# Kernel optimization log

Measured on AMD Instinct MI355X. Metric: run time of the kernel, lower is better.

Reference implementation:

```python
"""Conditioned hybrid decoder trunk: 4 layers of a causal hybrid stack.

Even layers: one combined input projection feeds two parallel head groups,
  A = LongNet-style dilated sliding-window attention, mixture of (window, dilation)
      pairs (128,1), (512,4), (2048,16), merged by softmax denominators, and
  B = Griffin RG-LRU recurrent branch (width-4 causal depthwise conv, block-diagonal
      gates, gated linear recurrence) multiplied by a GeLU gate branch.
  Outputs are concatenated and mapped by one output projection.
Odd layers: one combined input projection feeds
  C = sliding-window (128) grouped-query attention with learned per-head sinks,
      computed in banded 128-query blocks, and
  D = S5-style complex-diagonal MIMO state-space layer (ZOH, associative scan) + GLU.
  Outputs are concatenated and mapped by one output projection.
Every layer: RMSNorm pre-norm + adaLN shift/scale/gate from conditioning c for both the
mixer and the gated ConvFFN channel mixer (causal depthwise conv width 3). Final RMSNorm.

Inputs:  x (BATCH, SEQ, D_MODEL) f32, c (BATCH, D_MODEL) f32, positions (BATCH, SEQ) int32,
         plus all parameters (see setup_inputs).
Output:  (BATCH, SEQ, D_MODEL).
"""
import math
import jax, jax.numpy as jnp
from jax import lax

D_MODEL = 2048
BATCH = 4
SEQ = 2048
DEPTH = 4

N_EVEN = (DEPTH + 1) // 2
N_ODD = DEPTH // 2
BLOCK = 128
ROPE_THETA = 10000.0
NORM_EPS = 1e-6

A_HEAD_DIM = 128
A_HEADS = D_MODEL // 2 // A_HEAD_DIM
A_WIDTH = A_HEADS * A_HEAD_DIM
A_PATTERNS = ((128, 1), (512, 4), (2048, 16))
B_WIDTH = D_MODEL // 2
B_BLOCKS = 8
B_BLOCK_DIM = B_WIDTH // B_BLOCKS
B_CONV = 4
LRU_C = 8.0
EVEN_IN = 3 * A_WIDTH + 2 * B_WIDTH
EVEN_MIX = A_WIDTH + B_WIDTH

C_HEAD_DIM = 64
C_HEADS = D_MODEL // 2 // C_HEAD_DIM
C_KV_HEADS = C_HEADS // 8
C_GROUP = C_HEADS // C_KV_HEADS
C_WIDTH = C_HEADS * C_HEAD_DIM
C_KV_WIDTH = C_KV_HEADS * C_HEAD_DIM
C_WINDOW = 128
D_WIDTH = D_MODEL // 2
D_GROUP_DIM = 16
D_GROUPS = D_WIDTH // D_GROUP_DIM
D_STATE = 64
ODD_IN = C_WIDTH + 2 * C_KV_WIDTH + D_WIDTH
ODD_MIX = C_WIDTH + D_WIDTH

D_FF = ((8 * D_MODEL // 3 + 127) // 128) * 128
FFN_CONV = 3


F32 = jnp.float32


def rmsnorm(x, g):
    x32 = x.astype(F32)
    y = x32 * lax.rsqrt(jnp.mean(x32 * x32, axis=-1, keepdims=True) + NORM_EPS)
    return (y * g.astype(F32)).astype(x.dtype)


def modulate(h, shift, scale):
    return (h.astype(F32) * (1.0 + scale[:, None]) + shift[:, None]).astype(h.dtype)


def rope(x, positions):
    half = x.shape[-1] // 2
    inv = ROPE_THETA ** (-jnp.arange(half, dtype=F32) / half)
    ang = positions.astype(F32)[..., None] * inv
    cos, sin = jnp.cos(ang)[:, :, None, :], jnp.sin(ang)[:, :, None, :]
    x1, x2 = x[..., :half].astype(F32), x[..., half:].astype(F32)
    return jnp.concatenate([x1 * cos - x2 * sin, x2 * cos + x1 * sin], axis=-1)


def causal_dwconv(x, w, b):
    k, s = w.shape[0], x.shape[1]
    xp = jnp.pad(x, ((0, 0), (k - 1, 0), (0, 0)))
    out = b
    for i in range(k):
        out = out + w[i] * xp[:, i:i + s]
    return out


def linear_scan(a, b):
    def combine(l, r):
        al, bl = l
        ar, br = r
        return ar * al, ar * bl + br
    _, h = lax.associative_scan(combine, (a, b), axis=1)
    return h


def banded_window_attention(q, k, v, max_dist):
    '''Causal window softmax attention in banded query blocks.
    q: (N, R, L, Dh) (R query heads share one k/v head), k, v: (N, L, Dh).
    Query t attends keys t-max_dist .. t. Returns normalised output (N, R, L, Dh)
    and log-sum-exp of the scores (N, R, L).'''
    n, r, l, dh = q.shape
    blk = min(BLOCK, l)
    nb = l // blk
    pad = -(-max_dist // blk) * blk
    span = pad + blk
    kp = jnp.pad(k.astype(F32), ((0, 0), (pad, 0), (0, 0)))
    vp = jnp.pad(v.astype(F32), ((0, 0), (pad, 0), (0, 0)))
    idx = jnp.arange(nb)[:, None] * blk + jnp.arange(span)[None, :]
    kb, vb = kp[:, idx], vp[:, idx]
    qb = q.astype(F32).reshape(n, r, nb, blk, dh)
    s = jnp.einsum('nrbqd,nbkd->nrbqk', qb, kb) * (dh ** -0.5)
    qi = jnp.arange(blk)[:, None]
    kj = jnp.arange(span)[None, :]
    dist = qi + pad - kj
    kpos = jnp.arange(nb)[:, None, None] * blk + kj[None] - pad
    valid = (dist >= 0) & (dist <= max_dist) & (kpos >= 0)
    s = jnp.where(valid, s, -jnp.inf)
    m = jnp.max(s, axis=-1, keepdims=True)
    p = jnp.exp(s - m)
    den = jnp.sum(p, axis=-1)
    o = jnp.einsum('nrbqk,nbkd->nrbqd', p, vb) / den[..., None]
    lse = m[..., 0] + jnp.log(den)
    return o.reshape(n, r, l, dh), lse.reshape(n, r, l)


def dilated_window_attention(q, k, v):
    b, s, h, dh = q.shape
    outs, lses = [], []
    for window, dil in A_PATTERNS:
        l = s // dil
        def to_sub(t):
            return t.reshape(b, l, dil, h, dh).transpose(0, 2, 3, 1, 4).reshape(b * dil * h, l, dh)
        o, lse = banded_window_attention(to_sub(q)[:, None], to_sub(k), to_sub(v), window // dil)
        outs.append(o.reshape(b, dil, h, l, dh).transpose(0, 3, 1, 2, 4).reshape(b, s, h, dh))
        lses.append(lse.reshape(b, dil, h, l).transpose(0, 3, 1, 2).reshape(b, s, h))
    w = jax.nn.softmax(jnp.stack(lses, axis=0), axis=0)
    return jnp.einsum('pbsh,pbshd->bshd', w, jnp.stack(outs, axis=0))


def rg_lru(xb, conv_w, conv_b, ga_w, ga_b, gx_w, gx_b, lam):
    b, s, _ = xb.shape
    xc = causal_dwconv(xb.astype(F32), conv_w.astype(F32), conv_b.astype(F32))
    xh = xc.reshape(b, s, B_BLOCKS, B_BLOCK_DIM)
    r = jax.nn.sigmoid(jnp.einsum('bshi,hij->bshj', xh, ga_w.astype(F32)).reshape(b, s, B_WIDTH) + ga_b.astype(F32))
    i = jax.nn.sigmoid(jnp.einsum('bshi,hij->bshj', xh, gx_w.astype(F32)).reshape(b, s, B_WIDTH) + gx_b.astype(F32))
    log_a = -LRU_C * r * jax.nn.softplus(-lam.astype(F32))
    a = jnp.exp(log_a)
    mult = jnp.sqrt(-jnp.expm1(2.0 * log_a))
    return linear_scan(a, mult * (i * xc))


def sink_window_attention(q, k, v, sinks):
    b, s, _, dh = q.shape
    qg = q.reshape(b, s, C_KV_HEADS, C_GROUP, dh).transpose(0, 2, 3, 1, 4).reshape(b * C_KV_HEADS, C_GROUP, s, dh)
    kg = k.transpose(0, 2, 1, 3).reshape(b * C_KV_HEADS, s, dh)
    vg = v.transpose(0, 2, 1, 3).reshape(b * C_KV_HEADS, s, dh)
    o, lse = banded_window_attention(qg, kg, vg, C_WINDOW - 1)
    sink = sinks.astype(F32).reshape(1, C_KV_HEADS, C_GROUP, 1)
    keep = jax.nn.sigmoid(lse.reshape(b, C_KV_HEADS, C_GROUP, s) - sink)
    o = o.reshape(b, C_KV_HEADS, C_GROUP, s, dh) * keep[..., None]
    return o.transpose(0, 3, 1, 2, 4).reshape(b, s, C_WIDTH)


def s5_ssm(u, a_re, a_im, b_re, b_im, c_re, c_im, d_skip, log_dt, glu_w, glu_b):
    b, s, _ = u.shape
    u32 = u.astype(F32).reshape(b, s, D_GROUPS, D_GROUP_DIM)
    lam = lax.complex(a_re.astype(F32), a_im.astype(F32))
    dt = jnp.exp(log_dt.astype(F32))[:, None]
    a_bar = jnp.exp(lam * dt)
    b_mat = lax.complex(b_re.astype(F32), b_im.astype(F32))
    b_bar = ((a_bar - 1.0) / lam)[..., None] * b_mat
    bu = jnp.einsum('bsgc,gpc->bsgp', u32.astype(jnp.complex64), b_bar)
    state = linear_scan(jnp.broadcast_to(a_bar, bu.shape), bu)
    c_mat = lax.complex(c_re.astype(F32), c_im.astype(F32))
    y = jnp.einsum('bsgp,gcp->bsgc', state, c_mat).real + d_skip.astype(F32).reshape(D_GROUPS, D_GROUP_DIM) * u32
    z = jax.nn.gelu(y.reshape(b, s, D_WIDTH))
    return z * jax.nn.sigmoid(z @ glu_w.astype(F32) + glu_b.astype(F32))


def even_mixer(h, positions, w_in, conv_w, conv_b, ga_w, ga_b, gx_w, gx_b, lam, w_out):
    b, s, _ = h.shape
    proj = h @ w_in
    q, k, v, xb, yb = jnp.split(proj, [A_WIDTH, 2 * A_WIDTH, 3 * A_WIDTH, 3 * A_WIDTH + B_WIDTH], axis=-1)
    q = rope(q.reshape(b, s, A_HEADS, A_HEAD_DIM), positions)
    k = rope(k.reshape(b, s, A_HEADS, A_HEAD_DIM), positions)
    attn = dilated_window_attention(q, k, v.reshape(b, s, A_HEADS, A_HEAD_DIM)).reshape(b, s, A_WIDTH)
    lru = rg_lru(xb, conv_w, conv_b, ga_w, ga_b, gx_w, gx_b, lam) * jax.nn.gelu(yb.astype(F32))
    return jnp.concatenate([attn, lru], axis=-1).astype(h.dtype) @ w_out


def odd_mixer(h, positions, w_in, sinks, a_re, a_im, b_re, b_im, c_re, c_im, d_skip, log_dt, glu_w, glu_b, w_out):
    b, s, _ = h.shape
    proj = h @ w_in
    q, k, v, u = jnp.split(proj, [C_WIDTH, C_WIDTH + C_KV_WIDTH, C_WIDTH + 2 * C_KV_WIDTH], axis=-1)
    q = rope(q.reshape(b, s, C_HEADS, C_HEAD_DIM), positions)
    k = rope(k.reshape(b, s, C_KV_HEADS, C_HEAD_DIM), positions)
    attn = sink_window_attention(q, k, v.reshape(b, s, C_KV_HEADS, C_HEAD_DIM), sinks)
    ssm = s5_ssm(u, a_re, a_im, b_re, b_im, c_re, c_im, d_skip, log_dt, glu_w, glu_b)
    return jnp.concatenate([attn, ssm], axis=-1).astype(h.dtype) @ w_out


def conv_ffn(h, w_in, conv_w, conv_b, w_out):
    u = causal_dwconv((h @ w_in).astype(F32), conv_w.astype(F32), conv_b.astype(F32))
    g, v = jnp.split(u, 2, axis=-1)
    return (jax.nn.gelu(g) * v).astype(h.dtype) @ w_out


def setup_inputs(seed: int = 0) -> dict:
    key = jax.random.key(seed)
    ks = iter(jax.random.split(key, 48))

    def nrm(shape, scale):
        return scale * jax.random.normal(next(ks), shape, F32)

    def unif(shape, lo, hi):
        return jax.random.uniform(next(ks), shape, F32, lo, hi)

    x = nrm((BATCH, SEQ, D_MODEL), 1.0)
    c = nrm((BATCH, D_MODEL), 1.0)
    positions = (jax.random.randint(next(ks), (BATCH, 1), 0, 1024, dtype=jnp.int32)
                 + jnp.arange(SEQ, dtype=jnp.int32)[None, :])
    gate_offset = jnp.repeat(jnp.array([0.0, 0.0, 1.0, 0.0, 0.0, 1.0], F32), D_MODEL)
    ada_w = nrm((DEPTH, D_MODEL, 6 * D_MODEL), 0.1 * D_MODEL ** -0.5)
    ada_b = nrm((DEPTH, 6 * D_MODEL), 0.02) + gate_offset
    norm_mix = 1.0 + nrm((DEPTH, D_MODEL), 0.05)
    norm_ffn = 1.0 + nrm((DEPTH, D_MODEL), 0.05)
    norm_final = 1.0 + nrm((D_MODEL,), 0.05)

    ev_w_in = nrm((N_EVEN, D_MODEL, EVEN_IN), D_MODEL ** -0.5)
    ev_conv_w = nrm((N_EVEN, B_CONV, B_WIDTH), B_CONV ** -0.5)
    ev_conv_b = nrm((N_EVEN, B_WIDTH), 0.02)
    ev_gate_a_w = nrm((N_EVEN, B_BLOCKS, B_BLOCK_DIM, B_BLOCK_DIM), B_BLOCK_DIM ** -0.5)
    ev_gate_a_b = nrm((N_EVEN, B_WIDTH), 0.02)
    ev_gate_x_w = nrm((N_EVEN, B_BLOCKS, B_BLOCK_DIM, B_BLOCK_DIM), B_BLOCK_DIM ** -0.5)
    ev_gate_x_b = nrm((N_EVEN, B_WIDTH), 0.02)
    a_pow_c = unif((N_EVEN, B_WIDTH), 0.9, 0.999)
    a_base = a_pow_c ** (1.0 / LRU_C)
    ev_lambda = jnp.log(a_base) - jnp.log1p(-a_base)
    ev_w_out = nrm((N_EVEN, EVEN_MIX, D_MODEL), EVEN_MIX ** -0.5)

    od_w_in = nrm((N_ODD, D_MODEL, ODD_IN), D_MODEL ** -0.5)
    od_sinks = 3.0 + nrm((N_ODD, C_HEADS), 1.0)
    od_a_re = -0.5 + nrm((N_ODD, D_GROUPS, D_STATE), 0.01)
    od_a_im = math.pi * jnp.arange(D_STATE, dtype=F32) + nrm((N_ODD, D_GROUPS, D_STATE), 0.01)
    od_b_re = nrm((N_ODD, D_GROUPS, D_STATE, D_GROUP_DIM), (2.0 * D_GROUP_DIM) ** -0.5)
    od_b_im = nrm((N_ODD, D_GROUPS, D_STATE, D_GROUP_DIM), (2.0 * D_GROUP_DIM) ** -0.5)
    od_c_re = nrm((N_ODD, D_GROUPS, D_GROUP_DIM, D_STATE), (2.0 * D_STATE) ** -0.5)
    od_c_im = nrm((N_ODD, D_GROUPS, D_GROUP_DIM, D_STATE), (2.0 * D_STATE) ** -0.5)
    od_d = nrm((N_ODD, D_WIDTH), 0.5)
    od_log_dt = unif((N_ODD, D_GROUPS), math.log(1e-3), math.log(1e-1))
    od_glu_w = nrm((N_ODD, D_WIDTH, D_WIDTH), D_WIDTH ** -0.5)
    od_glu_b = nrm((N_ODD, D_WIDTH), 0.02)
    od_w_out = nrm((N_ODD, ODD_MIX, D_MODEL), ODD_MIX ** -0.5)

    ffn_w_in = nrm((DEPTH, D_MODEL, 2 * D_FF), D_MODEL ** -0.5)
    ffn_conv_w = nrm((DEPTH, FFN_CONV, 2 * D_FF), FFN_CONV ** -0.5)
    ffn_conv_b = nrm((DEPTH, 2 * D_FF), 0.02)
    ffn_w_out = nrm((DEPTH, D_FF, D_MODEL), D_FF ** -0.5)

    return {'x': x, 'c': c, 'positions': positions,
            'ada_w': ada_w, 'ada_b': ada_b, 'norm_mix': norm_mix, 'norm_ffn': norm_ffn, 'norm_final': norm_final,
            'ev_w_in': ev_w_in, 'ev_conv_w': ev_conv_w, 'ev_conv_b': ev_conv_b,
            'ev_gate_a_w': ev_gate_a_w, 'ev_gate_a_b': ev_gate_a_b, 'ev_gate_x_w': ev_gate_x_w, 'ev_gate_x_b': ev_gate_x_b,
            'ev_lambda': ev_lambda, 'ev_w_out': ev_w_out,
            'od_w_in': od_w_in, 'od_sinks': od_sinks, 'od_a_re': od_a_re, 'od_a_im': od_a_im,
            'od_b_re': od_b_re, 'od_b_im': od_b_im, 'od_c_re': od_c_re, 'od_c_im': od_c_im,
            'od_d': od_d, 'od_log_dt': od_log_dt, 'od_glu_w': od_glu_w, 'od_glu_b': od_glu_b, 'od_w_out': od_w_out,
            'ffn_w_in': ffn_w_in, 'ffn_conv_w': ffn_conv_w, 'ffn_conv_b': ffn_conv_b, 'ffn_w_out': ffn_w_out}


def reference(x, c, positions, ada_w, ada_b, norm_mix, norm_ffn, norm_final,
              ev_w_in, ev_conv_w, ev_conv_b, ev_gate_a_w, ev_gate_a_b, ev_gate_x_w, ev_gate_x_b, ev_lambda, ev_w_out,
              od_w_in, od_sinks, od_a_re, od_a_im, od_b_re, od_b_im, od_c_re, od_c_im, od_d, od_log_dt,
              od_glu_w, od_glu_b, od_w_out,
              ffn_w_in, ffn_conv_w, ffn_conv_b, ffn_w_out):
    cond = jax.nn.silu(c.astype(F32))
    for layer in range(DEPTH):
        mod = cond @ ada_w[layer].astype(F32) + ada_b[layer].astype(F32)
        sh1, sc1, g1, sh2, sc2, g2 = jnp.split(mod, 6, axis=-1)
        h = modulate(rmsnorm(x, norm_mix[layer]), sh1, sc1)
        if layer % 2 == 0:
            e = layer // 2
            y = even_mixer(h, positions, ev_w_in[e], ev_conv_w[e], ev_conv_b[e], ev_gate_a_w[e], ev_gate_a_b[e],
                           ev_gate_x_w[e], ev_gate_x_b[e], ev_lambda[e], ev_w_out[e])
        else:
            o = layer // 2
            y = odd_mixer(h, positions, od_w_in[o], od_sinks[o], od_a_re[o], od_a_im[o], od_b_re[o], od_b_im[o],
                          od_c_re[o], od_c_im[o], od_d[o], od_log_dt[o], od_glu_w[o], od_glu_b[o], od_w_out[o])
        x = x + (g1[:, None] * y.astype(F32)).astype(x.dtype)
        h = modulate(rmsnorm(x, norm_ffn[layer]), sh2, sc2)
        f = conv_ffn(h, ffn_w_in[layer], ffn_conv_w[layer], ffn_conv_b[layer], ffn_w_out[layer])
        x = x + (g2[:, None] * f.astype(F32)).astype(x.dtype)
    return rmsnorm(x, norm_final)
```

## Files before the change

kernel.hip:

```cpp
#include <hip/hip_runtime.h>
#include <cstdio>
#include <cstdint>
namespace pg8 {
#define PG8_LAS __attribute__((address_space(3)))
typedef unsigned short bf16_t;
typedef short bf16x8 __attribute__((ext_vector_type(8)));
typedef float f32x4 __attribute__((ext_vector_type(4)));
typedef unsigned u32x4 __attribute__((ext_vector_type(4)));
typedef unsigned u32x2 __attribute__((ext_vector_type(2)));
constexpr int BM = 256, BK = 64, HALF = 128, HTB = HALF * BK * 2  , STAGE_BYTES = 8 * HTB, NXCD = 8, WGM = 8;

__host__ __device__ __forceinline__ int lds_byte(int r, int c) { const int st = (r >> 4) * 2 + (c >> 5), rr = r & 15, cc = c & 31, ob = rr * 64 + cc * 2; return st * 1024 + (ob ^ (((ob >> 9) & 1) << 5)); }
__host__ __device__ __forceinline__ void stage_rc(int b, int& R, int& C) { const int st = b / 1024, sb = b % 1024, swz = sb ^ (((sb >> 9) & 1) << 5); R = (st >> 1) * 16 + swz / 64; C = (st & 1) * 32 + (swz % 64) / 2; }
__host__ __device__ __forceinline__ int perm32(int rho) { const int n = rho >> 4, i = rho & 15; return 8 * (i >> 2) + 4 * n + (i & 3); }

struct Unit { int pm, pn; };
struct Gemm { const bf16_t* A; const bf16_t* Bt; int M, N, K; };

struct StaticOrder {
    int nM, nN, nwg, G, c;
    __host__ __device__ void init(int M, int N, int G_, int c_) { nM = M / BM; nN = N / BM; nwg = nM * nN; G = G_; c = c_; }
    __host__ __device__ bool next(int i, Unit& u) const {
        const long L = (long)i * G + c; if (L >= nwg) return false;
        int wgid = (int)L; { const int q = nwg / NXCD, r = nwg % NXCD, xcd = wgid % NXCD, off = wgid / NXCD; wgid = (xcd < r ? xcd * (q + 1) : r * (q + 1) + (xcd - r) * q) + off; }
        const int nig = WGM * nN, gid = wgid / nig, fm = gid * WGM, gsz = (nM - fm) < WGM ? (nM - fm) : WGM;
        u.pm = fm + ((wgid % nig) % gsz); u.pn = (wgid % nig) / gsz; return true;
    }
    __device__ __forceinline__ void a_ready(const Unit&) const {}
    __device__ __forceinline__ void done(const Unit&) const {}
};

__device__ __forceinline__ unsigned cvt_pk_bf16(float lo, float hi) { unsigned r; asm volatile("v_cvt_pk_bf16_f32 %0, %1, %2" : "=v"(r) : "v"(lo), "v"(hi)); return r; }
__device__ __forceinline__ u32x4 pack8(const f32x4 a, const f32x4 b) { u32x4 w; w.x = cvt_pk_bf16(a[0], a[1]); w.y = cvt_pk_bf16(a[2], a[3]); w.z = cvt_pk_bf16(b[0], b[1]); w.w = cvt_pk_bf16(b[2], b[3]); return w; }
__device__ __forceinline__ float bf_lo(unsigned w) { return __uint_as_float(w << 16); }
__device__ __forceinline__ float bf_hi(unsigned w) { return __uint_as_float(w & 0xffff0000u); }
__device__ __forceinline__ float gelu_tanh(float x) {
    const float u = x * (0.7978845608f + 0.0356774081f * x * x);
    const float e = __builtin_amdgcn_exp2f(-2.885390082f * u);
    return x * __builtin_amdgcn_rcpf(1.0f + e);
}
__device__ __forceinline__ f32x4 gelu4(const f32x4 v) { return (f32x4){gelu_tanh(v[0]), gelu_tanh(v[1]), gelu_tanh(v[2]), gelu_tanh(v[3])}; }
__device__ __forceinline__ float sigmoidf_fast(float x) { return __builtin_amdgcn_rcpf(1.0f + __builtin_amdgcn_exp2f(-1.4426950409f * x)); }

__device__ __forceinline__ void build_rtab(const float* ssp, int row_base, PG8_LAS float* rtab, int wr, int wc, int fr, int fq) {
    const int t = (wr * 4 + wc) * 64 + fq * 16 + fr, row = t >> 1, hf = t & 1; const float* p = ssp + (size_t)(row_base + row) * 32 + 16 * hf;
    const f32x4 p0 = *(const f32x4*)p, p1 = *(const f32x4*)(p + 4), p2 = *(const f32x4*)(p + 8), p3 = *(const f32x4*)(p + 12);
    float s = (((p0[0] + p0[1]) + (p0[2] + p0[3])) + ((p1[0] + p1[1]) + (p1[2] + p1[3]))) + (((p2[0] + p2[1]) + (p2[2] + p2[3])) + ((p3[0] + p3[1]) + (p3[2] + p3[3])));
    s += __shfl_xor(s, 1);
    if (hf == 0) rtab[row] = rsqrtf(s * (1.0f / 2048.0f) + 1e-6f);
    asm volatile("s_waitcnt lgkmcnt(0)" ::: "memory"); __builtin_amdgcn_s_barrier(); asm volatile("" ::: "memory");
}

struct EpiStore {
    static constexpr bool PERM = true, AFTER_DRAIN = false;
    bf16_t* O; int ldc;
    __device__ __forceinline__ void operator()(const f32x4 (&acc)[2][2][4][2], const Unit& u, int wr, int wc, int fr, int fq) const {
        const int row0 = u.pm * BM + wr * 64 + fr, col0 = u.pn * BM + wc * 32 + 8 * fq;
#pragma unroll
        for (int ai = 0; ai < 2; ++ai)
#pragma unroll
            for (int m = 0; m < 4; ++m) { bf16_t* rowp = O + (size_t)(row0 + ai * HALF + m * 16) * ldc + col0;
#pragma unroll
                for (int bj = 0; bj < 2; ++bj) *(u32x4*)(rowp + bj * HALF) = pack8(acc[ai][bj][m][0], acc[ai][bj][m][1]); }
    }
};

struct EpiEvenIn {
    static constexpr bool PERM = true, AFTER_DRAIN = false;
    bf16_t *Q; const float *cosT, *sinT; float qscale; const float *ss, *cv; PG8_LAS float* rtab;
    __device__ __forceinline__ void operator()(const f32x4 (&acc)[2][2][4][2], const Unit& u, int wr, int wc, int fr, int fq) const {
        const int row0 = u.pm * BM + wr * 64 + fr;
        build_rtab(ss, u.pm * BM, rtab, wr, wc, fr, fq);
        f32x4 cv4[2][2];
#pragma unroll
        for (int bj = 0; bj < 2; ++bj)
#pragma unroll
            for (int n = 0; n < 2; ++n) cv4[bj][n] = *(const f32x4*)(cv + (size_t)(u.pm >> 3) * 5120 + u.pn * BM + bj * HALF + wc * 32 + 8 * fq + 4 * n);
        if (u.pn < 8) {
            bf16_t* dst = Q + (size_t)(u.pn >> 2) * (8u << 20); const float sc = (u.pn < 4) ? qscale : 1.0f;
            const int head = (u.pn & 3) * 2 + (wc >> 1), i0 = (wc & 1) * 32 + 8 * fq;
#pragma unroll
            for (int ai = 0; ai < 2; ++ai)
#pragma unroll
                for (int m = 0; m < 4; ++m) { const int row = row0 + ai * HALF + m * 16; const float rrm = rtab[wr * 64 + ai * HALF + m * 16 + fr];
                    const f32x4 c0 = *(const f32x4*)(cosT + (size_t)row * 64 + i0), c1 = *(const f32x4*)(cosT + (size_t)row * 64 + i0 + 4);
                    const f32x4 s0 = *(const f32x4*)(sinT + (size_t)row * 64 + i0), s1 = *(const f32x4*)(sinT + (size_t)row * 64 + i0 + 4);
                    const f32x4 a0 = acc[ai][0][m][0] * rrm + cv4[0][0], a1 = acc[ai][0][m][1] * rrm + cv4[0][1], b0 = acc[ai][1][m][0] * rrm + cv4[1][0], b1 = acc[ai][1][m][1] * rrm + cv4[1][1];
                    const f32x4 o10 = (a0 * c0 - b0 * s0) * sc, o11 = (a1 * c1 - b1 * s1) * sc, o20 = (b0 * c0 + a0 * s0) * sc, o21 = (b1 * c1 + a1 * s1) * sc;
                    bf16_t* rp = dst + (size_t)row * 1024 + head * 128 + i0;
                    *(u32x4*)(rp) = pack8(o10, o11); *(u32x4*)(rp + 64) = pack8(o20, o21); }
        } else {
            const int sel = (u.pn - 8) >> 2; bf16_t* dst = Q + (size_t)(u.pn >> 2) * (8u << 20); const int col0 = (u.pn & 3) * 256 + wc * 32 + 8 * fq;
#pragma unroll
            for (int ai = 0; ai < 2; ++ai)
#pragma unroll
                for (int m = 0; m < 4; ++m) { bf16_t* rowp = dst + (size_t)(row0 + ai * HALF + m * 16) * 1024 + col0; const float rrm = rtab[wr * 64 + ai * HALF + m * 16 + fr];
#pragma unroll
                    for (int bj = 0; bj < 2; ++bj) { f32x4 v0 = acc[ai][bj][m][0] * rrm + cv4[bj][0], v1 = acc[ai][bj][m][1] * rrm + cv4[bj][1];
                        if (sel == 2) { v0 = gelu4(v0); v1 = gelu4(v1); }
                        *(u32x4*)(rowp + bj * HALF) = pack8(v0, v1); } }
        }
    }
};

struct EpiOddIn {
    static constexpr bool PERM = true, AFTER_DRAIN = false;
    bf16_t *Q, *K, *V, *U; const float *cosT, *sinT; float qscale; const float *ss, *cv; PG8_LAS float* rtab;
    __device__ __forceinline__ void operator()(const f32x4 (&acc)[2][2][4][2], const Unit& u, int wr, int wc, int fr, int fq) const {
        const int row0 = u.pm * BM + wr * 64 + fr;
        build_rtab(ss, u.pm * BM, rtab, wr, wc, fr, fq);
        f32x4 cv4[2][2];
#pragma unroll
        for (int bj = 0; bj < 2; ++bj)
#pragma unroll
            for (int n = 0; n < 2; ++n) cv4[bj][n] = *(const f32x4*)(cv + (size_t)(u.pm >> 3) * 2304 + u.pn * BM + bj * HALF + wc * 32 + 8 * fq + 4 * n);
        if (u.pn < 4 || (u.pn == 4 && wc < 2)) {
            const bool isq = u.pn < 4; const float sc = isq ? qscale : 1.0f;
            bf16_t* dst = isq ? Q + (u.pn * 4 + wc) * 64 : K + wc * 64; const int pitch = isq ? 1024 : 128;
#pragma unroll
            for (int ai = 0; ai < 2; ++ai)
#pragma unroll
                for (int m = 0; m < 4; ++m) { const int row = row0 + ai * HALF + m * 16; const float rrm = rtab[wr * 64 + ai * HALF + m * 16 + fr];
                    const f32x4 c0 = *(const f32x4*)(cosT + (size_t)row * 32 + 8 * fq), c1 = *(const f32x4*)(cosT + (size_t)row * 32 + 8 * fq + 4);
                    const f32x4 s0 = *(const f32x4*)(sinT + (size_t)row * 32 + 8 * fq), s1 = *(const f32x4*)(sinT + (size_t)row * 32 + 8 * fq + 4);
                    const f32x4 a0 = acc[ai][0][m][0] * rrm + cv4[0][0], a1 = acc[ai][0][m][1] * rrm + cv4[0][1], b0 = acc[ai][1][m][0] * rrm + cv4[1][0], b1 = acc[ai][1][m][1] * rrm + cv4[1][1];
                    const f32x4 o10 = (a0 * c0 - b0 * s0) * sc, o11 = (a1 * c1 - b1 * s1) * sc, o20 = (b0 * c0 + a0 * s0) * sc, o21 = (b1 * c1 + a1 * s1) * sc;
                    bf16_t* rp = dst + (size_t)row * pitch + 8 * fq;
                    *(u32x4*)(rp) = pack8(o10, o11); *(u32x4*)(rp + 32) = pack8(o20, o21); }
        } else if (u.pn == 4) {
#pragma unroll
            for (int ai = 0; ai < 2; ++ai)
#pragma unroll
                for (int m = 0; m < 4; ++m) { bf16_t* rowp = V + (size_t)(row0 + ai * HALF + m * 16) * 128 + (wc - 2) * 32 + 8 * fq; const float rrm = rtab[wr * 64 + ai * HALF + m * 16 + fr];
#pragma unroll
                    for (int bj = 0; bj < 2; ++bj) *(u32x4*)(rowp + bj * 64) = pack8(acc[ai][bj][m][0] * rrm + cv4[bj][0], acc[ai][bj][m][1] * rrm + cv4[bj][1]); }
        } else {
            const int col0 = (u.pn - 5) * 256 + wc * 32 + 8 * fq;
#pragma unroll
            for (int ai = 0; ai < 2; ++ai)
#pragma unroll
                for (int m = 0; m < 4; ++m) { bf16_t* rowp = U + ((size_t)(col0 >> 4) * 8192 + (size_t)(row0 + ai * HALF + m * 16)) * 16 + (col0 & 8); const float rrm = rtab[wr * 64 + ai * HALF + m * 16 + fr];
#pragma unroll
                    for (int bj = 0; bj < 2; ++bj) *(u32x4*)(rowp + (size_t)bj * 8 * 8192 * 16) = pack8(acc[ai][bj][m][0] * rrm + cv4[bj][0], acc[ai][bj][m][1] * rrm + cv4[bj][1]); }
        }
    }
};

struct EpiResid {
    static constexpr bool PERM = true, AFTER_DRAIN = false;
    const float* base; float* out; const float* gate; bf16_t* Hn; const float* gn; const float* scn; float* ssn;
    __device__ __forceinline__ void operator()(const f32x4 (&acc)[2][2][4][2], const Unit& u, int wr, int wc, int fr, int fq) const {
        const int row0 = u.pm * BM + wr * 64 + fr, col0 = u.pn * BM + wc * 32 + 8 * fq; const float* gp = gate + (size_t)(u.pm >> 3) * 12288 + col0;
        f32x4 gv[2][2], an[2][2];
#pragma unroll
        for (int bj = 0; bj < 2; ++bj)
#pragma unroll
            for (int n = 0; n < 2; ++n) { gv[bj][n] = *(const f32x4*)(gp + bj * HALF + n * 4);
                an[bj][n] = Hn ? *(const f32x4*)(gn + col0 + bj * HALF + n * 4) * (1.0f + *(const f32x4*)(scn + (size_t)(u.pm >> 3) * 12288 + col0 + bj * HALF + n * 4)) : (f32x4){0.f, 0.f, 0.f, 0.f}; }
#pragma unroll
        for (int ai = 0; ai < 2; ++ai)
#pragma unroll
            for (int m = 0; m < 4; ++m) { const int row = row0 + ai * HALF + m * 16; const size_t off = (size_t)row * 2048 + col0; float s2 = 0.f;
#pragma unroll
                for (int bj = 0; bj < 2; ++bj) { const f32x4 b0 = *(const f32x4*)(base + off + bj * HALF), b1 = *(const f32x4*)(base + off + bj * HALF + 4);
                    const f32x4 o0 = b0 + gv[bj][0] * acc[ai][bj][m][0], o1 = b1 + gv[bj][1] * acc[ai][bj][m][1];
                    *(f32x4*)(out + off + bj * HALF) = o0; *(f32x4*)(out + off + bj * HALF + 4) = o1;
                    if (Hn) { s2 += ((o0[0] * o0[0] + o0[1] * o0[1]) + (o0[2] * o0[2] + o0[3] * o0[3])) + ((o1[0] * o1[0] + o1[1] * o1[1]) + (o1[2] * o1[2] + o1[3] * o1[3]));
                        *(u32x4*)(Hn + off + bj * HALF) = pack8(o0 * an[bj][0], o1 * an[bj][1]); } }
                if (Hn) { s2 += __shfl_xor(s2, 16); s2 += __shfl_xor(s2, 32); if (fq == 0) ssn[(size_t)row * 32 + u.pn * 4 + wc] = s2; }
            }
    }
};

struct EpiGlu {
    static constexpr bool PERM = true, AFTER_DRAIN = false;
    const bf16_t* Z; bf16_t* MIX; const float* gb;
    __device__ __forceinline__ void operator()(const f32x4 (&acc)[2][2][4][2], const Unit& u, int wr, int wc, int fr, int fq) const {
        const int row0 = u.pm * BM + wr * 64 + fr, col0 = u.pn * BM + wc * 32 + 8 * fq;
        f32x4 bv[2][2];
#pragma unroll
        for (int bj = 0; bj < 2; ++bj)
#pragma unroll
            for (int n = 0; n < 2; ++n) bv[bj][n] = *(const f32x4*)(gb + col0 + bj * HALF + 4 * n);
#pragma unroll
        for (int ai = 0; ai < 2; ++ai)
#pragma unroll
            for (int m = 0; m < 4; ++m) { const size_t row = (size_t)(row0 + ai * HALF + m * 16);
#pragma unroll
                for (int bj = 0; bj < 2; ++bj) { const u32x4 zr = *(const u32x4*)(Z + row * 1024 + col0 + bj * HALF);
                    const f32x4 v0 = acc[ai][bj][m][0] + bv[bj][0], v1 = acc[ai][bj][m][1] + bv[bj][1];
                    const f32x4 z0 = (f32x4){bf_lo(zr.x), bf_hi(zr.x), bf_lo(zr.y), bf_hi(zr.y)}, z1 = (f32x4){bf_lo(zr.z), bf_hi(zr.z), bf_lo(zr.w), bf_hi(zr.w)};
                    const f32x4 o0 = (f32x4){z0[0] * sigmoidf_fast(v0[0]), z0[1] * sigmoidf_fast(v0[1]), z0[2] * sigmoidf_fast(v0[2]), z0[3] * sigmoidf_fast(v0[3])};
                    const f32x4 o1 = (f32x4){z1[0] * sigmoidf_fast(v1[0]), z1[1] * sigmoidf_fast(v1[1]), z1[2] * sigmoidf_fast(v1[2]), z1[3] * sigmoidf_fast(v1[3])};
                    *(u32x4*)(MIX + row * 2048 + 1024 + col0 + bj * HALF) = pack8(o0, o1); } }
    }
};

__device__ __forceinline__ float dpp_ror1(float v) { return __builtin_bit_cast(float, __builtin_amdgcn_update_dpp(0, __builtin_bit_cast(int, v), 0x121, 0xf, 0xf, false)); }
__device__ __forceinline__ float dpp_ror2(float v) { return __builtin_bit_cast(float, __builtin_amdgcn_update_dpp(0, __builtin_bit_cast(int, v), 0x122, 0xf, 0xf, false)); }
__device__ __forceinline__ float dpp_shr1(float old, float v) { return __builtin_bit_cast(float, __builtin_amdgcn_update_dpp(__builtin_bit_cast(int, old), __builtin_bit_cast(int, v), 0x111, 0xf, 0xf, false)); }
__device__ __forceinline__ float dpp_shr2(float old, float v) { return __builtin_bit_cast(float, __builtin_amdgcn_update_dpp(__builtin_bit_cast(int, old), __builtin_bit_cast(int, v), 0x112, 0xf, 0xf, false)); }
struct EpiFfnIn {
    static constexpr bool PERM = true, AFTER_DRAIN = false;
    bf16_t* ACT; float* halo_first; float* halo_last; const float* cw; const float* cb; PG8_LAS float* exch; const float *ss, *cv;
    __device__ __forceinline__ void operator()(f32x4 (&acc)[2][2][4][2], const Unit& u, int wr, int wc, int fr, int fq) const {
        asm volatile("" : "+v"(fr), "+v"(fq));
        const int jj0 = wc * 32 + 8 * fq, jcol = u.pn * 128 + jj0;
        build_rtab(ss, u.pm * BM, exch + 1536, wr, wc, fr, fq);
        {
            f32x4 cv4[2][2];
#pragma unroll
            for (int bj = 0; bj < 2; ++bj)
#pragma unroll
                for (int n = 0; n < 2; ++n) cv4[bj][n] = *(const f32x4*)(cv + (size_t)(u.pm >> 3) * 11008 + u.pn * BM + bj * HALF + jj0 + 4 * n);
#pragma unroll
            for (int ai = 0; ai < 2; ++ai)
#pragma unroll
                for (int m = 0; m < 4; ++m) { const float r = exch[1536 + ai * HALF + wr * 64 + m * 16 + fr];
#pragma unroll
                    for (int bj = 0; bj < 2; ++bj)
#pragma unroll
                        for (int n = 0; n < 2; ++n) acc[ai][bj][m][n] = acc[ai][bj][m][n] * r + cv4[bj][n]; }
        }
        if (fr >= 14) { const int r2 = fr - 14;
#pragma unroll
            for (int bj = 0; bj < 2; ++bj)
#pragma unroll
                for (int n = 0; n < 2; ++n) {
                    *(PG8_LAS f32x4*)(exch + ((wr * 2 + r2) * 2 + bj) * 128 + jj0 + 4 * n) = acc[0][bj][3][n];
                    if (wr == 0) *(PG8_LAS f32x4*)(exch + ((2 * 2 + r2) * 2 + bj) * 128 + jj0 + 4 * n) = acc[1][bj][3][n];
                    else *(f32x4*)(halo_last + ((size_t)(u.pm * 2 + r2) * 2 + bj) * 5504 + jcol + 4 * n) = acc[1][bj][3][n];
                } }
        if (wr == 0 && fr < 2) {
#pragma unroll
            for (int bj = 0; bj < 2; ++bj)
#pragma unroll
                for (int n = 0; n < 2; ++n) *(f32x4*)(halo_first + ((size_t)(u.pm * 2 + fr) * 2 + bj) * 5504 + jcol + 4 * n) = acc[0][bj][0][n]; }
        asm volatile("s_waitcnt lgkmcnt(0)" ::: "memory"); __builtin_amdgcn_s_barrier(); asm volatile("" ::: "memory");
        const bool seq_start = (u.pm & 7) == 0;
#pragma unroll
        for (int n = 0; n < 2; ++n) {
            f32x4 w0[2], w1[2], w2[2], bb[2];
#pragma unroll
            for (int bj = 0; bj < 2; ++bj) { const int col = bj * 5504 + jcol + 4 * n;
                w0[bj] = *(const f32x4*)(cw + col); w1[bj] = *(const f32x4*)(cw + 11008 + col); w2[bj] = *(const f32x4*)(cw + 22016 + col); bb[bj] = *(const f32x4*)(cb + col); }
#pragma unroll
            for (int ai = 0; ai < 2; ++ai) {
                f32x4 prev[2];
                const int slot = 2 * ai + wr - 1;
#pragma unroll
                for (int bj = 0; bj < 2; ++bj) prev[bj] = (slot >= 0) ? *(const PG8_LAS f32x4*)(exch + ((slot * 2 + (fr & 1)) * 2 + bj) * 128 + jj0 + 4 * n) : (f32x4){0.f, 0.f, 0.f, 0.f};
#pragma unroll
                for (int m = 0; m < 4; ++m) {
                    f32x4 cv[2];
#pragma unroll
                    for (int bj = 0; bj < 2; ++bj) { const f32x4 cur = acc[ai][bj][m][n]; f32x4 o;
#pragma unroll
                        for (int q = 0; q < 4; ++q) { const float um1 = dpp_shr1(dpp_ror1(prev[bj][q]), cur[q]), um2 = dpp_shr2(dpp_ror2(prev[bj][q]), cur[q]);
                            o[q] = bb[bj][q] + w0[bj][q] * um2 + w1[bj][q] * um1 + w2[bj][q] * cur[q]; }
                        cv[bj] = o; prev[bj] = cur; }
                    const f32x4 o0 = gelu4(cv[0]) * cv[1];
                    const bool skip = (ai == 0 && m == 0) && wr == 0 && fr < 2 && !seq_start;
                    if (!skip) { u32x2 w; w.x = cvt_pk_bf16(o0[0], o0[1]); w.y = cvt_pk_bf16(o0[2], o0[3]); *(u32x2*)(ACT + (size_t)(u.pm * BM + ai * HALF + wr * 64 + m * 16 + fr) * 5504 + jcol + 4 * n) = w; }
                }
            }
        }
    }
};
template <class Epi, class Sched, bool ALIGN_EPI = false, bool SP2 = false>
__device__ __forceinline__ void gemm_phase(PG8_LAS unsigned char* lds, const Gemm g, const Sched& S, const Epi& E, int tid_in) {
    int tid = tid_in; asm volatile("" : "+v"(tid));
    const int wid = __builtin_amdgcn_readfirstlane(tid >> 6), lane = tid & 63, wr = wid >> 2, wc = wid & 3, fr = lane & 15, fq = lane >> 4;
    const int K = g.K, nt = K / BK;
    unsigned voffA[2], voffB[2];
#pragma unroll
    for (int i = 0; i < 2; ++i) { int R, C; stage_rc(tid * 16 + i * 8192, R, C); const int Rb = Epi::PERM ? ((R & ~31) + perm32(R & 31)) : R;
        voffA[i] = (unsigned)(R * K + C) * 2u; voffB[i] = (unsigned)(Rb * K + C) * 2u; }
    const size_t kstep = (size_t)(BK * 2);
    const size_t hstep = (size_t)HALF * K * 2;
    const size_t tstep = 2 * hstep;
    const unsigned ldsw = (unsigned)wid * 1024u;
    const int aoff = lds_byte(wr * 64 + fr, fq * 8), boff = lds_byte(wc * 32 + fr, fq * 8);
#define PG8_SA(b, h) (((b) * 2 + (h)) * HTB)
#define PG8_SB(b, h) ((4 + (b) * 2 + (h)) * HTB)
#define PG8_STAGE(bufoff, gbase, voff) do { _Pragma("unroll") for (int _i = 0; _i < 2; ++_i) \
        __builtin_amdgcn_global_load_lds((const unsigned*)((const char*)(gbase) + (voff)[_i]), (PG8_LAS unsigned*)(lds + (bufoff) + ldsw + _i * 8192), 16, 0, 0); } while (0)
#define PG8_LDA(dst, b, h) do { _Pragma("unroll") for (int m = 0; m < 4; ++m) _Pragma("unroll") for (int k = 0; k < 2; ++k) dst[m][k] = *(const PG8_LAS bf16x8*)(lds + PG8_SA(b, h) + aoff + m * 2048 + k * 1024); } while (0)
#define PG8_LDB(dst, b, h) do { _Pragma("unroll") for (int n = 0; n < 2; ++n) _Pragma("unroll") for (int k = 0; k < 2; ++k) dst[n][k] = *(const PG8_LAS bf16x8*)(lds + PG8_SB(b, h) + boff + n * 2048 + k * 1024); } while (0)
#define PG8_MMA(ai, bj, At, Bt) do { __builtin_amdgcn_s_setprio(1); _Pragma("unroll") for (int m = 0; m < 4; ++m) _Pragma("unroll") for (int n = 0; n < 2; ++n) _Pragma("unroll") for (int k = 0; k < 2; ++k) \
        acc[ai][bj][m][n] = __builtin_amdgcn_mfma_f32_16x16x32_bf16(Bt[n][k], At[m][k], acc[ai][bj][m][n], 0, 0, 0); __builtin_amdgcn_s_setprio(0); } while (0)
#define PG8_WAIT_V(n) asm volatile("s_waitcnt vmcnt(" #n ")" ::: "memory")
#define PG8_WAIT_L(n) asm volatile("s_waitcnt lgkmcnt(" #n ")" ::: "memory")
#define PG8_BAR __builtin_amdgcn_s_barrier()
#define PG8_SCHED __builtin_amdgcn_sched_barrier(0)
    Unit cur, nxt; int ui = 0;
    if (!S.next(0, cur)) return;
    f32x4 acc[2][2][4][2];
#pragma unroll
    for (int a = 0; a < 2; ++a)
#pragma unroll
        for (int b = 0; b < 2; ++b)
#pragma unroll
            for (int m = 0; m < 4; ++m)
#pragma unroll
                for (int n = 0; n < 2; ++n) acc[a][b][m][n] = (f32x4){0.f, 0.f, 0.f, 0.f};
    bf16x8 At[4][2], B0[2][2], B1[2][2];
    const char* cA = (const char*)g.A + (size_t)cur.pm * tstep; const char* cB = (const char*)g.Bt + (size_t)cur.pn * tstep;
    S.a_ready(cur);
    if constexpr (SP2) {
        PG8_STAGE(PG8_SB(0, 0), cB, voffB); PG8_STAGE(PG8_SB(0, 1), cB + hstep, voffB); PG8_STAGE(PG8_SA(0, 0), cA, voffA); PG8_STAGE(PG8_SA(0, 1), cA + hstep, voffA);
        if (wr == 1) PG8_BAR;
        PG8_WAIT_V(2); PG8_BAR;
        PG8_STAGE(PG8_SB(1, 0), cB + kstep, voffB); PG8_STAGE(PG8_SA(1, 0), cA + kstep, voffA); PG8_STAGE(PG8_SB(1, 1), cB + hstep + kstep, voffB);
        PG8_WAIT_V(6); PG8_BAR;
    } else {
        PG8_STAGE(PG8_SB(0, 0), cB, voffB); PG8_STAGE(PG8_SA(0, 0), cA, voffA); PG8_STAGE(PG8_SB(0, 1), cB + hstep, voffB); PG8_STAGE(PG8_SA(0, 1), cA + hstep, voffA);
        if (wr == 1) PG8_BAR;
        PG8_WAIT_V(4); PG8_BAR;
        PG8_STAGE(PG8_SB(1, 0), cB + kstep, voffB); PG8_STAGE(PG8_SA(1, 0), cA + kstep, voffA); PG8_STAGE(PG8_SB(1, 1), cB + hstep + kstep, voffB);
        PG8_WAIT_V(6); PG8_BAR;
    }
    for (;;) {
        const bool has_next = S.next(ui + 1, nxt);
        const char* nA = has_next ? (const char*)g.A + (size_t)nxt.pm * tstep : cA; const char* nB = has_next ? (const char*)g.Bt + (size_t)nxt.pn * tstep : cB;
        for (int t = 0; t < nt; t += 2) {
            const bool last = (t == nt - 2);
            const char* a1 = cA + (size_t)(t + 1) * kstep;
            const char* a2 = last ? nA : cA + (size_t)(t + 2) * kstep; const char* b2 = last ? nB : cB + (size_t)(t + 2) * kstep;
            const char* a3 = a2 + kstep; const char* b3 = b2 + kstep;
            if (last && has_next) S.a_ready(nxt);
            if constexpr (SP2) {
            PG8_LDB(B0, 0, 0); PG8_LDB(B1, 0, 1); PG8_SCHED; PG8_LDA(At, 0, 0); PG8_STAGE(PG8_SA(1, 1), a1 + hstep, voffA);
            PG8_WAIT_V(8); PG8_WAIT_L(0); PG8_BAR; PG8_MMA(0, 0, At, B0); PG8_MMA(0, 1, At, B1); PG8_BAR; PG8_SCHED;
            PG8_LDA(At, 0, 1); PG8_STAGE(PG8_SB(0, 0), b2, voffB); PG8_STAGE(PG8_SB(0, 1), b2 + hstep, voffB); PG8_STAGE(PG8_SA(0, 0), a2, voffA);
            PG8_WAIT_V(8); PG8_WAIT_L(0); PG8_BAR; PG8_MMA(1, 0, At, B0); PG8_MMA(1, 1, At, B1); PG8_BAR; PG8_SCHED;
            PG8_LDB(B0, 1, 0); PG8_LDB(B1, 1, 1); PG8_SCHED; PG8_LDA(At, 1, 0); PG8_STAGE(PG8_SA(0, 1), a2 + hstep, voffA);
            PG8_WAIT_V(8); PG8_WAIT_L(0); PG8_BAR; PG8_MMA(0, 0, At, B0); PG8_MMA(0, 1, At, B1); PG8_BAR; PG8_SCHED;
            PG8_LDA(At, 1, 1); PG8_STAGE(PG8_SB(1, 0), b3, voffB); PG8_STAGE(PG8_SB(1, 1), b3 + hstep, voffB); PG8_STAGE(PG8_SA(1, 0), a3, voffA);
            PG8_WAIT_V(8); PG8_WAIT_L(0); PG8_BAR; PG8_MMA(1, 0, At, B0); PG8_MMA(1, 1, At, B1); PG8_BAR; PG8_SCHED;
            } else {
            PG8_LDB(B0, 0, 0); PG8_SCHED; PG8_LDA(At, 0, 0); PG8_STAGE(PG8_SA(1, 1), a1 + hstep, voffA);
            PG8_WAIT_L(8); PG8_BAR; PG8_WAIT_L(0); PG8_MMA(0, 0, At, B0); PG8_BAR; PG8_SCHED;
            PG8_LDB(B1, 0, 1); PG8_STAGE(PG8_SB(0, 0), b2, voffB);
            PG8_BAR; PG8_WAIT_L(0); PG8_MMA(0, 1, At, B1); PG8_BAR;
            PG8_LDA(At, 0, 1); PG8_STAGE(PG8_SA(0, 0), a2, voffA);
            PG8_BAR; PG8_WAIT_L(0); PG8_MMA(1, 0, At, B0); PG8_BAR; PG8_SCHED;
            PG8_STAGE(PG8_SB(0, 1), b2 + hstep, voffB);
            PG8_WAIT_V(6); PG8_BAR; PG8_MMA(1, 1, At, B1); PG8_BAR;
            PG8_LDB(B0, 1, 0); PG8_SCHED; PG8_LDA(At, 1, 0); PG8_STAGE(PG8_SA(0, 1), a2 + hstep, voffA);
            PG8_WAIT_L(8); PG8_BAR; PG8_WAIT_L(0); PG8_MMA(0, 0, At, B0); PG8_BAR; PG8_SCHED;
            PG8_LDB(B1, 1, 1); PG8_STAGE(PG8_SB(1, 0), b3, voffB);
            PG8_BAR; PG8_WAIT_L(0); PG8_MMA(0, 1, At, B1); PG8_BAR;
            PG8_LDA(At, 1, 1); PG8_STAGE(PG8_SA(1, 0), a3, voffA);
            PG8_BAR; PG8_WAIT_L(0); PG8_MMA(1, 0, At, B0); PG8_BAR; PG8_SCHED;
            PG8_STAGE(PG8_SB(1, 1), b3 + hstep, voffB);
            PG8_WAIT_V(6); PG8_BAR; PG8_MMA(1, 1, At, B1); PG8_BAR;
            }
        }
        if constexpr (ALIGN_EPI) { if (wr == 0) PG8_BAR; }
        if constexpr (!Epi::AFTER_DRAIN) { E(acc, cur, wr, wc, fr, fq); S.done(cur); }
        if (!has_next) break;
#pragma unroll
        for (int a = 0; a < 2; ++a)
#pragma unroll
            for (int b = 0; b < 2; ++b)
#pragma unroll
                for (int m = 0; m < 4; ++m)
#pragma unroll
                    for (int n = 0; n < 2; ++n) acc[a][b][m][n] = (f32x4){0.f, 0.f, 0.f, 0.f};
        cur = nxt; cA = nA; cB = nB; ++ui;
        if constexpr (ALIGN_EPI) { if (wr == 1) PG8_BAR; }
    }
    PG8_WAIT_V(0);
    if constexpr (!ALIGN_EPI) { if (wr == 0) PG8_BAR; }
    PG8_BAR;
    if constexpr (Epi::AFTER_DRAIN) { E.fused(acc, cur, wr, wc, fr, fq, lds, wid, lane); S.done(cur); }
#undef PG8_SA
#undef PG8_SB
#undef PG8_STAGE
#undef PG8_LDA
#undef PG8_LDB
#undef PG8_MMA
#undef PG8_WAIT_V
#undef PG8_WAIT_L
#undef PG8_BAR
#undef PG8_SCHED
}
}

constexpr int DM = 2048, NB = 4, SEQ = 2048, MT = NB * SEQ, NLAYER = 4;
constexpr int EVEN_IN = 5120, ODD_IN = 2304, DFF = 5504, DFF2 = 11008;
constexpr float LOG2E = 1.4426950408889634f;
constexpr float QSCALE_A = 0.08838834764831845f * LOG2E;
constexpr float QSCALE_C = 0.125f * LOG2E;
enum { I_X = 0, I_C, I_POS, I_ADA_W, I_ADA_B, I_NORM_MIX, I_NORM_FFN, I_NORM_FINAL,
       I_EV_W_IN, I_EV_CONV_W, I_EV_CONV_B, I_EV_GA_W, I_EV_GA_B, I_EV_GX_W, I_EV_GX_B, I_EV_LAMBDA, I_EV_W_OUT,
       I_OD_W_IN, I_OD_SINKS, I_OD_A_RE, I_OD_A_IM, I_OD_B_RE, I_OD_B_IM, I_OD_C_RE, I_OD_C_IM, I_OD_D, I_OD_LOG_DT, I_OD_GLU_W, I_OD_GLU_B, I_OD_W_OUT,
       I_FFN_W_IN, I_FFN_CONV_W, I_FFN_CONV_B, I_FFN_W_OUT, N_INPUTS };
constexpr size_t MiB = 1u << 20;
constexpr size_t WS_CTL = 0, CTL_ZERO_BYTES = 2 * MiB;
constexpr size_t WS_SS = 516 * MiB;
constexpr size_t WS_CVEC = 524288;
constexpr int CV_EVIN = 0, CV_ODIN = 2 * 4 * 5120, CV_FFIN = CV_ODIN + 2 * 4 * 2304;
constexpr int CV_TOTAL = CV_FFIN + 4 * 4 * 11008;
constexpr size_t WS_CVPART = 526 * MiB;
constexpr size_t WS_MOD = 11 * MiB;
constexpr size_t WS_COSA = 2 * MiB, WS_SINA = 4 * MiB, WS_COSC = 6 * MiB, WS_SINC = 7 * MiB;
constexpr size_t WS_S5T = 8 * MiB;
constexpr size_t WS_WGATE = 10 * MiB;
constexpr size_t WS_W_EVIN = 12 * MiB, WS_W_EVOUT = 52 * MiB, WS_W_ODIN = 68 * MiB, WS_W_ODOUT = 86 * MiB, WS_W_GLU = 102 * MiB, WS_W_FFIN = 106 * MiB, WS_W_FFOUT = 278 * MiB;
constexpr size_t WS_H = 364 * MiB, WS_MIX = 396 * MiB, WS_Q = 428 * MiB, WS_K = 444 * MiB, WS_V = 460 * MiB, WS_XB = 476 * MiB, WS_YB = 492 * MiB;
constexpr size_t WS_XC = 508 * MiB, WS_LA = 540 * MiB, WS_LB = 572 * MiB, WS_UFF = 604 * MiB, WS_ACT = 776 * MiB, WS_END = 862 * MiB;
constexpr size_t WS_HALO_F = 508 * MiB, WS_HALO_L = 512 * MiB;
constexpr int CW_BAR = 4096;
constexpr int RING_BYTES = 131072, LDSCTL_OFF = 143360, LDS_BYTES = 147456;

#define GAS __attribute__((address_space(1)))
#define LAS __attribute__((address_space(3)))
typedef unsigned short bf16;
typedef float f32x4 __attribute__((ext_vector_type(4)));
typedef float f32x2 __attribute__((ext_vector_type(2)));
typedef unsigned u32x4 __attribute__((ext_vector_type(4)));
typedef unsigned u32x2 __attribute__((ext_vector_type(2)));
#define LDS_WAIT() asm volatile("s_waitcnt lgkmcnt(0)" ::: "memory")
using pg8::cvt_pk_bf16; using pg8::bf_lo; using pg8::bf_hi; using pg8::gelu_tanh;
__device__ __forceinline__ float wave_sum(float v) {
#pragma unroll
    for (int o = 1; o < 64; o <<= 1) v += __shfl_xor(v, o);
    return v;
}
__device__ __forceinline__ unsigned short f2bf(float f) { return (unsigned short)(cvt_pk_bf16(f, 0.f) & 0xffffu); }
__device__ __forceinline__ float bf2f(unsigned short b) { return __uint_as_float(((unsigned)b) << 16); }

struct Params { const float* in[N_INPUTS]; float* out; unsigned char* ws; int lo, hi, li, pad; };
typedef const __attribute__((address_space(4))) Params* KP;
#define KPREF(P, kp0) KP kp_ = (kp0); asm volatile("" : "+s"(kp_)); const __attribute__((address_space(4))) Params& P = *kp_
#define PHASE_IDS() int tid; asm volatile("v_mbcnt_lo_u32_b32 %0, -1, 0\n\tv_mbcnt_hi_u32_b32 %0, -1, %0" : "=v"(tid)); tid += kwave_ * 64;     const int lane = tid & 63, wave = __builtin_amdgcn_readfirstlane(tid >> 6); int bx = blockIdx.x; asm volatile("" : "+s"(bx)); const int G = gridDim.x; (void)lane; (void)wave; (void)G
#define XB_TMO      128
#define XB_XCNT(j)  (256  + 64 * (j))
#define XB_XSUB(j)  (1280 + 64 * (j))
#define XB_XGEN(j)  (2304 + 64 * (j))
#define XB_TOP      3328
#define XB_TOPGEN   3392
#define XCD_BAR_WORDS 3456
#define XB_SPIN_CAP (1u << 18)
#define LAS __attribute__((address_space(3)))

__device__ __forceinline__ unsigned xb_ld(unsigned* p)              { return __hip_atomic_load(p, __ATOMIC_RELAXED, __HIP_MEMORY_SCOPE_AGENT); }
__device__ __forceinline__ unsigned xb_add(unsigned* p, unsigned v) { return __hip_atomic_fetch_add(p, v, __ATOMIC_RELAXED, __HIP_MEMORY_SCOPE_AGENT); }
__device__ __forceinline__ unsigned xb_xcc_id() { return (unsigned)__builtin_amdgcn_s_getreg((3 << 11) | 20) & 0xFu; }
#define XB_SPIN(cond, bar) do { unsigned _sp = 0; while (cond) { __builtin_amdgcn_s_sleep(1); \
    if ((++_sp & 255u) == 0u) { if (xb_ld(&(bar)[XB_TMO])) break; if (_sp > XB_SPIN_CAP) { atomicAdd(&(bar)[XB_TMO], 1u); break; } } } } while (0)

struct XcdBarrier {
    unsigned* bar; unsigned x; unsigned w0;
    volatile LAS unsigned* st;
};

__device__ __forceinline__ XcdBarrier xcd_barrier_post(unsigned* bar, volatile LAS unsigned* st) {
    XcdBarrier b; b.bar = bar; b.x = xb_xcc_id(); b.st = st;
    if (threadIdx.x == 0) (void)xb_add(&bar[XB_XCNT(b.x)], 1u);
    b.w0 = 0u;
    return b;
}
__device__ __forceinline__ void xcd_barrier_complete(unsigned* bar, unsigned x, unsigned& nloc, unsigned& nx) {
    const unsigned G = gridDim.x * gridDim.y * gridDim.z;
    unsigned sum, cnt, mine, sp = 0u;
    for (;;) {
        sum = 0u; cnt = 0u; mine = 0u;
#pragma unroll
        for (unsigned j = 0; j < 16; ++j) { const unsigned c = xb_ld(&bar[XB_XCNT(j)]); sum += c; cnt += (c > 0u) ? 1u : 0u; mine = (j == x) ? c : mine; }
        if (sum == G) break;
        __builtin_amdgcn_s_sleep(1);
        if ((++sp & 255u) == 0u) { if (xb_ld(&bar[XB_TMO])) break; if (sp > XB_SPIN_CAP) { atomicAdd(&bar[XB_TMO], 1u); break; } }
    }
    nloc = mine > 0u ? mine : 1u; nx = cnt > 0u ? cnt : 1u;
}

__device__ __forceinline__ void xcd_barrier(const XcdBarrier& b) {
    asm volatile("s_waitcnt vmcnt(0)" ::: "memory");
    __syncthreads();
    if (b.w0 != 0u && __builtin_amdgcn_mbcnt_hi(~0u, __builtin_amdgcn_mbcnt_lo(~0u, 0u)) == 0u) {
        unsigned* bar = b.bar;
        __builtin_amdgcn_s_waitcnt(0);
        unsigned nloc = b.st[0], nx = b.st[1];
        if (nloc == 0u) { xcd_barrier_complete(bar, b.x, nloc, nx); b.st[0] = nloc; b.st[1] = nx; }
        const unsigned old = xb_add(&bar[XB_XSUB(b.x)], 1u);
        const unsigned gen = old / nloc;
        if (old + 1u == (gen + 1u) * nloc) {
            __builtin_amdgcn_fence(__ATOMIC_RELEASE, "agent");
            asm volatile("s_waitcnt vmcnt(0)" ::: "memory");
            const unsigned og = xb_add(&bar[XB_TOP], 1u);
            const unsigned tg = og / nx;
            if (og + 1u == (tg + 1u) * nx) xb_add(&bar[XB_TOPGEN], 1u);
            else XB_SPIN(xb_ld(&bar[XB_TOPGEN]) == tg, bar);
            __builtin_amdgcn_fence(__ATOMIC_ACQUIRE, "agent");
            xb_add(&bar[XB_XGEN(b.x)], 1u);
            asm volatile("s_waitcnt vmcnt(0)" ::: "memory");
        } else {
            XB_SPIN(xb_ld(&bar[XB_XGEN(b.x)]) == gen, bar);
            __builtin_amdgcn_fence(__ATOMIC_ACQUIRE, "agent");
            asm volatile("s_waitcnt vmcnt(0)" ::: "memory");
        }
    }
    __syncthreads();
}
__device__ __forceinline__ void sincos_rev(double ang, float& s, float& c) {
    double rev = ang * 0.15915494309189535; rev -= floor(rev); const float fr = (float)rev;
    s = __builtin_amdgcn_sinf(fr); c = __builtin_amdgcn_cosf(fr);
}

constexpr size_t WS_S5TT = 604 * MiB, WS_S5T2 = 690 * MiB, WS_S5A32 = 707 * MiB;
__device__ __forceinline__ void s5_pre(KP kp0, LAS unsigned char* lds, int og, int tid) { KPREF(P, kp0);
    LAS float* apr = (LAS float*)lds; LAS float* api = apr + 33 * 64;
    LAS float* bbr = api + 33 * 64; LAS float* bbi = bbr + 1024;
    LAS float* cre = bbi + 1024; LAS float* cim = cre + 1024;
    LAS float* kern = cim + 1024;
    const int o = og >> 6, g = og & 63;
    const float dt = expf(P.in[I_OD_LOG_DT][og]);
    __syncthreads();
    for (int idx = tid; idx < 33 * 64; idx += 512) { const int k = idx >> 6, p = idx & 63; const float are = P.in[I_OD_A_RE][og * 64 + p], aim = P.in[I_OD_A_IM][og * 64 + p];
        const float er = expf((float)k * are * dt); float s, c; sincos_rev((double)k * (double)aim * (double)dt, s, c); apr[idx] = er * c; api[idx] = er * s; }
    for (int idx = tid; idx < 1024; idx += 512) { cre[idx] = P.in[I_OD_C_RE][(size_t)og * 1024 + idx]; cim[idx] = P.in[I_OD_C_IM][(size_t)og * 1024 + idx]; }
    __syncthreads();
    for (int idx = tid; idx < 1024; idx += 512) { const int p = idx >> 4; const float are = P.in[I_OD_A_RE][og * 64 + p], aim = P.in[I_OD_A_IM][og * 64 + p];
        const float xr = apr[64 + p] - 1.0f, xi = api[64 + p], den = 1.0f / (are * are + aim * aim), cr = (xr * are + xi * aim) * den, ci = (xi * are - xr * aim) * den;
        const float br = P.in[I_OD_B_RE][(size_t)og * 1024 + idx], bi = P.in[I_OD_B_IM][(size_t)og * 1024 + idx];
        bbr[idx] = cr * br - ci * bi; bbi[idx] = cr * bi + ci * br; }
    if (tid < 64) ((f32x2*)(P.ws + WS_S5A32))[og * 64 + tid] = (f32x2){apr[32 * 64 + tid], api[32 * 64 + tid]};
    __syncthreads();
    {
        const int pair = tid & 255, cp = pair >> 4, c = pair & 15, kh = tid >> 8; float acc[16];
#pragma unroll
        for (int kk = 0; kk < 16; ++kk) acc[kk] = 0.f;
        for (int p = 0; p < 64; ++p) { const float gr = cre[cp * 64 + p] * bbr[p * 16 + c] - cim[cp * 64 + p] * bbi[p * 16 + c], gi = cre[cp * 64 + p] * bbi[p * 16 + c] + cim[cp * 64 + p] * bbr[p * 16 + c];
#pragma unroll
            for (int kk = 0; kk < 16; ++kk) acc[kk] += gr * apr[(16 * kh + kk) * 64 + p] - gi * api[(16 * kh + kk) * 64 + p]; }
#pragma unroll
        for (int kk = 0; kk < 16; ++kk) kern[(16 * kh + kk) * 256 + pair] = acc[kk];
    }
    __syncthreads();
    bf16* TT = (bf16*)(P.ws + WS_S5TT) + (size_t)og * 512 * 640; bf16* T2 = (bf16*)(P.ws + WS_S5T2) + (size_t)og * 128 * 512;
    for (int idx = tid; idx < 512 * 64; idx += 512) { const int n = idx >> 6, ic = idx & 63, i = ic >> 1, ch = ic & 1, j = n >> 4, cp = n & 15; float v[8];
#pragma unroll
        for (int cc = 0; cc < 8; ++cc) v[cc] = (j >= i) ? kern[(j - i) * 256 + cp * 16 + 8 * ch + cc] : 0.f;
        u32x4 w; w.x = cvt_pk_bf16(v[0], v[1]); w.y = cvt_pk_bf16(v[2], v[3]); w.z = cvt_pk_bf16(v[4], v[5]); w.w = cvt_pk_bf16(v[6], v[7]);
        *(u32x4*)(TT + (size_t)n * 640 + i * 16 + 8 * ch) = w; }
    for (int idx = tid; idx < 512 * 16; idx += 512) { const int n = idx >> 4, q = idx & 15, j = n >> 4, cp = n & 15, im = q >> 3, p0 = (q & 7) * 8; float v[8];
#pragma unroll
        for (int cc = 0; cc < 8; ++cc) { const int p = p0 + cc; const float ar = apr[(j + 1) * 64 + p], ai = api[(j + 1) * 64 + p], cr = cre[cp * 64 + p], ci = cim[cp * 64 + p];
            v[cc] = im ? -(cr * ai + ci * ar) : (cr * ar - ci * ai); }
        u32x4 w; w.x = cvt_pk_bf16(v[0], v[1]); w.y = cvt_pk_bf16(v[2], v[3]); w.z = cvt_pk_bf16(v[4], v[5]); w.w = cvt_pk_bf16(v[6], v[7]);
        *(u32x4*)(TT + (size_t)n * 640 + 512 + 64 * im + p0) = w; }
    for (int idx = tid; idx < 128 * 64; idx += 512) { const int comp = idx >> 6, ic = idx & 63, i = ic >> 1, ch = ic & 1, p = comp & 63, im = comp >> 6; float v[8];
        const float ar = apr[(31 - i) * 64 + p], ai = api[(31 - i) * 64 + p];
#pragma unroll
        for (int cc = 0; cc < 8; ++cc) { const float br = bbr[p * 16 + 8 * ch + cc], bi = bbi[p * 16 + 8 * ch + cc]; v[cc] = im ? (ar * bi + ai * br) : (ar * br - ai * bi); }
        u32x4 w; w.x = cvt_pk_bf16(v[0], v[1]); w.y = cvt_pk_bf16(v[2], v[3]); w.z = cvt_pk_bf16(v[4], v[5]); w.w = cvt_pk_bf16(v[6], v[7]);
        *(u32x4*)(T2 + (size_t)comp * 512 + i * 16 + 8 * ch) = w; }
}


__device__ __forceinline__ void phase_ada(KP kp0, int kwave_, LAS unsigned char* lds) { KPREF(P, kp0); PHASE_IDS();
    LAS float* cond = (LAS float*)lds;
    LAS float* part = (LAS float*)(lds + 32768);
    const float* c = P.in[I_C];
    for (int i = tid; i < NB * DM; i += 512) { const float v = c[i]; cond[i] = v / (1.0f + __expf(-v)); }
    __syncthreads();
    float* mod = (float*)(P.ws + WS_MOD);
    for (int item = bx; item < 192; item += G) {
        const int l = item / 48, ng = item % 48;
        const float* W = P.in[I_ADA_W] + (size_t)l * DM * 12288 + (size_t)(wave * 256) * 12288 + ng * 256 + lane * 4;
        f32x4 a0 = {0.f, 0.f, 0.f, 0.f}, a1 = a0, a2 = a0, a3 = a0;
#pragma unroll 8
        for (int k = 0; k < 256; ++k) {
            const f32x4 w = *(const f32x4*)(W + (size_t)k * 12288); const int kk = wave * 256 + k;
            a0 += cond[kk] * w; a1 += cond[2048 + kk] * w; a2 += cond[4096 + kk] * w; a3 += cond[6144 + kk] * w;
        }
        LAS float* pp = part + wave * 1024 + lane * 4;
        *(LAS f32x4*)(pp) = a0; *(LAS f32x4*)(pp + 256) = a1; *(LAS f32x4*)(pp + 512) = a2; *(LAS f32x4*)(pp + 768) = a3;
        __syncthreads();
        for (int o = tid; o < 1024; o += 512) {
            float s = 0.f;
#pragma unroll
            for (int w = 0; w < 8; ++w) s += part[w * 1024 + o];
            const int b = o >> 8, cc = o & 255;
            mod[(size_t)(l * 4 + b) * 12288 + ng * 256 + cc] = s + P.in[I_ADA_B][l * 12288 + ng * 256 + cc];
        }
        __syncthreads();
    }
    if (bx >= 192 || G < 256) for (int og = (G < 256 ? bx : bx - 192); og < 128; og += (G < 256 ? G : 64)) s5_pre(kp0, lds, og, tid);
}

__constant__ int TRJOBS[7][8] = {
    {I_EV_W_IN, 2048, 5120, 2, 1, 12, CV_EVIN, 0}, {I_EV_W_OUT, 2048, 2048, 2, 0, 52, -1, 0}, {I_OD_W_IN, 2048, 2304, 2, 2, 68, CV_ODIN, 1}, {I_OD_W_OUT, 2048, 2048, 2, 0, 86, -1, 0},
    {I_OD_GLU_W, 1024, 1024, 2, 0, 102, -1, 0}, {I_FFN_W_IN, 2048, 11008, 4, 3, 106, CV_FFIN, 2}, {I_FFN_W_OUT, 5504, 2048, 4, 0, 278, -1, 0} };
__device__ __forceinline__ int cmap(int type, int n) {
    if (type == 1) { if (n >= 2048) return n; const int tile = n >> 8, j = n & 255, bj = j >> 7, jj = j & 127; return tile * 256 + (jj >> 6) * 128 + bj * 64 + (jj & 63); }
    if (type == 2) {
        if (n >= 1280) return n;
        if (n < 1024) { const int tile = n >> 8, j = n & 255, bj = j >> 7, jj = j & 127; return tile * 256 + (jj >> 5) * 64 + bj * 32 + (jj & 31); }
        const int j = n - 1024, bj = j >> 7, jj = j & 127; if (jj < 64) return 1024 + (jj >> 5) * 64 + bj * 32 + (jj & 31); return 1152 + bj * 64 + (jj - 64);
    }
    if (type == 3) { const int tile = n >> 8, j = n & 255; return (j >> 7) * 5504 + tile * 128 + (j & 127); }
    return n;
}
__device__ __forceinline__ void tr_item(const float* W, int K, int N, bf16* WT, int k0, int c0a, int c0b, int dstr0, LAS float* scr, int lane, float* cv, const float* sh) {
    const int csrc = ((lane & 8) ? c0b : c0a) + (lane & 7) * 4, cl = (lane & 15) * 4;
#pragma unroll
    for (int i = 0; i < 16; ++i) { const int kk = 4 * i + (lane >> 4); const f32x4 v = *(const f32x4*)(W + (size_t)(k0 + kk) * N + csrc);
        LAS float* d = scr + kk * 65 + cl; d[0] = v[0]; d[1] = v[1]; d[2] = v[2]; d[3] = v[3]; }
    LDS_WAIT(); asm volatile("" ::: "memory");
    const int c = lane & 7;
#pragma unroll
    for (int j = 0; j < 8; ++j) { const int n = (lane >> 3) + 8 * j; const LAS float* s = scr + (8 * c) * 65 + n;
        u32x4 o; o.x = cvt_pk_bf16(s[0 * 65], s[1 * 65]); o.y = cvt_pk_bf16(s[2 * 65], s[3 * 65]); o.z = cvt_pk_bf16(s[4 * 65], s[5 * 65]); o.w = cvt_pk_bf16(s[6 * 65], s[7 * 65]);
        *(u32x4*)(WT + (size_t)(dstr0 + n) * K + k0 + 8 * c) = o; }
    if (cv) { float a0 = 0.f, a1 = 0.f, a2 = 0.f, a3 = 0.f;
#pragma unroll 16
        for (int k = 0; k < 64; ++k) { const float w = scr[k * 65 + lane]; a0 += sh[k0 + k] * w; a1 += sh[12288 + k0 + k] * w; a2 += sh[2 * 12288 + k0 + k] * w; a3 += sh[3 * 12288 + k0 + k] * w; }
        cv[dstr0 + lane] = a0; cv[N + dstr0 + lane] = a1; cv[2 * N + dstr0 + lane] = a2; cv[3 * N + dstr0 + lane] = a3; }
    LDS_WAIT(); asm volatile("" ::: "memory");
}
__device__ __forceinline__ void phase_prep(KP kp0, int kwave_, LAS unsigned char* lds) { KPREF(P, kp0); PHASE_IDS();
    LAS float* scr = (LAS float*)(lds + wave * 16640);
    const int gw = bx * 8 + wave, NGW = G * 8;
    const float* mod = (const float*)(P.ws + WS_MOD); float* cvpart = (float*)(P.ws + WS_CVPART);
    int total = 0;
#pragma unroll
    for (int q = 0; q < 7; ++q) total += TRJOBS[q][3] * (TRJOBS[q][1] / 64) * (TRJOBS[q][2] / 64);
    for (int it = gw; it < total; it += NGW) {
        int r = it, j = 0;
#pragma unroll
        for (int q = 0; q < 6; ++q) { const int cnt = TRJOBS[q][3] * (TRJOBS[q][1] / 64) * (TRJOBS[q][2] / 64); if (j == q && r >= cnt) { r -= cnt; j = q + 1; } }
        const int K = TRJOBS[j][1], N = TRJOBS[j][2], per = (K / 64) * (N / 64), li = r / per, rr = r % per, nblk = N / 64, kb = rr / nblk, nb = rr % nblk, cvo = TRJOBS[j][6], sel = TRJOBS[j][7];
        const float* src = P.in[TRJOBS[j][0]] + (size_t)li * K * N;
        bf16* dst = (bf16*)(P.ws + (size_t)TRJOBS[j][5] * MiB) + (size_t)li * K * N;
        const int layer = sel == 0 ? 2 * li : (sel == 1 ? 2 * li + 1 : li);
        tr_item(src, K, N, dst, 64 * kb, cmap(TRJOBS[j][4], 64 * nb), cmap(TRJOBS[j][4], 64 * nb + 32), 64 * nb, scr, lane,
                cvo >= 0 ? cvpart + ((size_t)kb * CV_TOTAL + cvo + (size_t)li * 4 * N) : nullptr, mod + (size_t)layer * 4 * 12288 + (sel == 2 ? 3 * DM : 0));
    }
    for (int it = gw; it < 64; it += NGW) { const int mat = it >> 1, kb = it & 1, gate = mat & 1, eb = mat >> 1;
#pragma unroll
        for (int nb = 0; nb < 2; ++nb)
            tr_item(P.in[gate ? I_EV_GX_W : I_EV_GA_W] + (size_t)eb * 16384, 128, 128, (bf16*)(P.ws + WS_WGATE) + ((size_t)eb * 256 + gate * 128) * 128, 64 * kb, 64 * nb, 64 * nb + 32, 64 * nb, scr, lane, nullptr, nullptr); }
    const int gt = bx * 512 + tid, NT = G * 512;
    const int* pos = (const int*)P.in[I_POS];
    float* cosA = (float*)(P.ws + WS_COSA); float* sinA = (float*)(P.ws + WS_SINA); float* cosC = (float*)(P.ws + WS_COSC); float* sinC = (float*)(P.ws + WS_SINC);
    for (int idx = gt; idx < MT * 64; idx += NT) { const int row = idx >> 6, i = idx & 63;
        const double inv = exp2(-(double)i * (13.287712379549449 / 64.0)); float s, c; sincos_rev((double)pos[row] * inv, s, c); cosA[idx] = c; sinA[idx] = s; }
    for (int idx = gt; idx < MT * 32; idx += NT) { const int row = idx >> 5, i = idx & 31;
        const double inv = exp2(-(double)i * (13.287712379549449 / 32.0)); float s, c; sincos_rev((double)pos[row] * inv, s, c); cosC[idx] = c; sinC[idx] = s; }
    for (int idx = gt; idx < 2 * 64 * 64; idx += NT) { const int o = idx >> 12, g = (idx >> 6) & 63;
        const float are = P.in[I_OD_A_RE][idx], aim = P.in[I_OD_A_IM][idx], dt = expf(P.in[I_OD_LOG_DT][o * 64 + g]);
        const float er = expf(are * dt); float s, c; sincos_rev((double)aim * (double)dt, s, c);
        const float abr = er * c, abi = er * s, xr = abr - 1.0f, xi = abi, den = 1.0f / (are * are + aim * aim);
        const float cr = (xr * are + xi * aim) * den, ci = (xi * are - xr * aim) * den;
        f32x2* abar = (f32x2*)(P.ws + WS_S5T + (size_t)o * MiB); f32x2* bbar = (f32x2*)(P.ws + WS_S5T + (size_t)o * MiB + 65536);
        abar[idx & 4095] = (f32x2){abr, abi};
#pragma unroll
        for (int cc = 0; cc < 16; ++cc) { const float br = P.in[I_OD_B_RE][(size_t)idx * 16 + cc], bi = P.in[I_OD_B_IM][(size_t)idx * 16 + cc];
            bbar[(size_t)(idx & 4095) * 16 + cc] = (f32x2){cr * br - ci * bi, cr * bi + ci * br}; }
    }
}

__device__ __forceinline__ void phase_norm0(KP kp0, int kwave_) { KPREF(P, kp0); PHASE_IDS();
    const float* x = P.in[I_X]; const float* gwt = P.in[I_NORM_MIX];
    const float* modl = (const float*)(P.ws + WS_MOD);
    bf16* H = (bf16*)(P.ws + WS_H); float* ss = (float*)(P.ws + WS_SS);
    const int gw = bx * 8 + wave, NGW = G * 8;
    for (int row = gw; row < MT; row += NGW) {
        const f32x4* xr = (const f32x4*)(x + (size_t)row * DM) + lane;
        f32x4 v[8]; float s2 = 0.f;
#pragma unroll
        for (int j = 0; j < 8; ++j) { v[j] = xr[64 * j]; s2 += (v[j][0] * v[j][0] + v[j][1] * v[j][1]) + (v[j][2] * v[j][2] + v[j][3] * v[j][3]); }
        s2 = wave_sum(s2); if (lane < 32) ss[(size_t)row * 32 + lane] = lane == 0 ? s2 : 0.f;
        const float* sc = modl + (size_t)(row >> 11) * 12288 + DM;
        u32x2* o8 = (u32x2*)(H + (size_t)row * DM) + lane;
#pragma unroll
        for (int j = 0; j < 8; ++j) { const int col = (lane + 64 * j) * 4;
            const f32x4 y = v[j] * *(const f32x4*)(gwt + col) * (1.0f + *(const f32x4*)(sc + col));
            u32x2 w; w.x = cvt_pk_bf16(y[0], y[1]); w.y = cvt_pk_bf16(y[2], y[3]); o8[64 * j] = w; }
    }
    { const float* cvpart = (const float*)(P.ws + WS_CVPART); float* cvec = (float*)(P.ws + WS_CVEC);
      for (int i = bx * 512 + tid; i < CV_TOTAL; i += G * 512) { float s = 0.f;
#pragma unroll 8
          for (int kb = 0; kb < 32; ++kb) s += cvpart[(size_t)kb * CV_TOTAL + i];
          cvec[i] = s; } }
}
__device__ __forceinline__ void phase_final(KP kp0, int kwave_) { KPREF(P, kp0); PHASE_IDS();
    const float* gwt = P.in[I_NORM_FINAL];
    const int gw = bx * 8 + wave, NGW = G * 8;
    for (int row = gw; row < MT; row += NGW) {
        f32x4* xr = (f32x4*)(P.out + (size_t)row * DM) + lane;
        f32x4 v[8]; float ss = 0.f;
#pragma unroll
        for (int j = 0; j < 8; ++j) { v[j] = xr[64 * j]; ss += (v[j][0] * v[j][0] + v[j][1] * v[j][1]) + (v[j][2] * v[j][2] + v[j][3] * v[j][3]); }
        const float rstd = rsqrtf(wave_sum(ss) * (1.0f / DM) + 1e-6f);
#pragma unroll
        for (int j = 0; j < 8; ++j) { const int col = (lane + 64 * j) * 4; xr[64 * j] = v[j] * rstd * *(const f32x4*)(gwt + col); }
    }
}

__device__ __forceinline__ void phase_attn_a_naive(KP kp0, int kwave_) { KPREF(P, kp0); PHASE_IDS();
    const bf16* Q = (const bf16*)(P.ws + WS_Q); const bf16* K = (const bf16*)(P.ws + WS_K); const bf16* V = (const bf16*)(P.ws + WS_V); bf16* MIX = (bf16*)(P.ws + WS_MIX);
    const int gw = bx * 8 + wave, NGW = G * 8;
    for (int task = gw; task < MT * 8; task += NGW) {
        const int h = task & 7, row = task >> 3, b = row >> 11, t = row & 2047;
        const unsigned qw = *(const unsigned*)(Q + (size_t)row * 1024 + h * 128 + 2 * lane); const float q0 = bf_lo(qw), q1 = bf_hi(qw);
        float m = -INFINITY, l = 0.f, o0 = 0.f, o1 = 0.f;
        for (int pat = 0; pat < 3; ++pat) { const int dil = pat == 0 ? 1 : (pat == 1 ? 4 : 16);
            for (int j = 0; j <= 128; ++j) { const int tk = t - dil * j; if (tk < 0) break;
                const size_t kr = (size_t)(b * SEQ + tk) * 1024 + h * 128 + 2 * lane;
                const unsigned kw = *(const unsigned*)(K + kr), vw = *(const unsigned*)(V + kr);
                const float s = wave_sum(q0 * bf_lo(kw) + q1 * bf_hi(kw));
                const float mn = fmaxf(m, s), corr = exp2f(m - mn), p = exp2f(s - mn);
                l = l * corr + p; o0 = o0 * corr + p * bf_lo(vw); o1 = o1 * corr + p * bf_hi(vw); m = mn; } }
        const float inv = 1.0f / l;
        *(unsigned*)(MIX + (size_t)row * 2048 + h * 128 + 2 * lane) = cvt_pk_bf16(o0 * inv, o1 * inv);
    }
}
__device__ __forceinline__ void phase_attn_c_naive(KP kp0, int kwave_, int o_idx) { KPREF(P, kp0); PHASE_IDS();
    const bf16* Q = (const bf16*)(P.ws + WS_Q); const bf16* K = (const bf16*)(P.ws + WS_K); const bf16* V = (const bf16*)(P.ws + WS_V); bf16* MIX = (bf16*)(P.ws + WS_MIX);
    const int gw = bx * 8 + wave, NGW = G * 8;
    for (int task = gw; task < MT * 16; task += NGW) {
        const int h = task & 15, row = task >> 4, b = row >> 11, t = row & 2047, kvh = h >> 3;
        const float q = bf2f(Q[(size_t)row * 1024 + h * 64 + lane]);
        float m = -INFINITY, l = 0.f, o = 0.f;
        for (int tk = (t >= 127 ? t - 127 : 0); tk <= t; ++tk) {
            const size_t kr = (size_t)(b * SEQ + tk) * 128 + kvh * 64 + lane;
            const float s = wave_sum(q * bf2f(K[kr]));
            const float mn = fmaxf(m, s), corr = exp2f(m - mn), p = exp2f(s - mn);
            l = l * corr + p; o = o * corr + p * bf2f(V[kr]); m = mn; }
        const float sk = P.in[I_OD_SINKS][o_idx * 16 + h] * LOG2E;
        MIX[(size_t)row * 2048 + h * 64 + lane] = f2bf(o / (l + exp2f(sk - m)));
    }
}
__device__ __forceinline__ void phase_lru1_naive(KP kp0, int kwave_, int e) { KPREF(P, kp0); PHASE_IDS();
    const bf16* XB = (const bf16*)(P.ws + WS_XB); float* XC = (float*)(P.ws + WS_XC);
    const float* cw = P.in[I_EV_CONV_W] + (size_t)e * 4 * 1024; const float* cb = P.in[I_EV_CONV_B] + e * 1024;
    const int gt = bx * 512 + tid, NT = G * 512;
    for (int idx = gt; idx < MT * 1024; idx += NT) { const int row = idx >> 10, c = idx & 1023, t = row & 2047;
        float acc = cb[c];
#pragma unroll
        for (int i = 0; i < 4; ++i) { const int tt = t - 3 + i; if (tt >= 0) acc += cw[i * 1024 + c] * bf2f(XB[(size_t)(row - 3 + i) * 1024 + c]); }
        XC[idx] = acc; }
}
__device__ __forceinline__ void phase_lru2_naive(KP kp0, int kwave_, int e) { KPREF(P, kp0); PHASE_IDS();
    const float* XC = (const float*)(P.ws + WS_XC); float* LA = (float*)(P.ws + WS_LA); float* LB = (float*)(P.ws + WS_LB);
    const int gt = bx * 512 + tid, NT = G * 512;
    for (int idx = gt; idx < MT * 1024; idx += NT) { const int row = idx >> 10, c = idx & 1023, blk = c >> 7, j = c & 127;
        const float* xr = XC + (size_t)row * 1024 + blk * 128;
        const float* wa = P.in[I_EV_GA_W] + (size_t)((e * 8 + blk) * 128) * 128 + j; const float* wx = P.in[I_EV_GX_W] + (size_t)((e * 8 + blk) * 128) * 128 + j;
        float sa = P.in[I_EV_GA_B][e * 1024 + c], sx = P.in[I_EV_GX_B][e * 1024 + c];
#pragma unroll 8
        for (int i = 0; i < 128; ++i) { const float xv = xr[i]; sa += xv * wa[i * 128]; sx += xv * wx[i * 128]; }
        const float r = 1.0f / (1.0f + expf(-sa)), ig = 1.0f / (1.0f + expf(-sx));
        const float sp = log1pf(expf(-P.in[I_EV_LAMBDA][e * 1024 + c]));
        const float log_a = -8.0f * r * sp, a = expf(log_a), mult = sqrtf(-expm1f(2.0f * log_a));
        LA[idx] = a; LB[idx] = mult * ig * xr[j]; }
}
__device__ __forceinline__ void phase_lru3_naive(KP kp0, int kwave_) { KPREF(P, kp0); PHASE_IDS();
    const float* LA = (const float*)(P.ws + WS_LA); const float* LB = (const float*)(P.ws + WS_LB); const bf16* YB = (const bf16*)(P.ws + WS_YB); bf16* MIX = (bf16*)(P.ws + WS_MIX);
    if (wave != 0) return;
    for (int task = bx; task < 64; task += G) { const int b = task >> 4, c = (task & 15) * 64 + lane;
        float h = 0.f;
#pragma unroll 8
        for (int t = 0; t < SEQ; ++t) { const size_t idx = (size_t)(b * SEQ + t) * 1024 + c;
            h = LA[idx] * h + LB[idx];
            MIX[(size_t)(b * SEQ + t) * 2048 + 1024 + c] = f2bf(h * bf2f(YB[idx])); } }
}
__device__ __forceinline__ void phase_s5_naive(KP kp0, int kwave_, int o_idx) { KPREF(P, kp0); PHASE_IDS();
    const bf16* U = (const bf16*)(P.ws + WS_XB); bf16* Z = (bf16*)(P.ws + WS_YB);
    if (wave != 0) return;
    for (int bg = bx; bg < 256; bg += G) { const int b = bg >> 6, g = bg & 63;
        const f32x2 ab = ((const f32x2*)(P.ws + WS_S5T + (size_t)o_idx * MiB))[g * 64 + lane];
        const f32x2* bbp = (const f32x2*)(P.ws + WS_S5T + (size_t)o_idx * MiB + 65536) + (size_t)(g * 64 + lane) * 16;
        f32x2 bb[16]; float cre[16], cim[16], dsk[16];
#pragma unroll
        for (int c = 0; c < 16; ++c) { bb[c] = bbp[c];
            cre[c] = P.in[I_OD_C_RE][((size_t)(o_idx * 64 + g) * 16 + c) * 64 + lane]; cim[c] = P.in[I_OD_C_IM][((size_t)(o_idx * 64 + g) * 16 + c) * 64 + lane];
            dsk[c] = P.in[I_OD_D][o_idx * 1024 + g * 16 + c]; }
        float hr = 0.f, hi = 0.f;
        for (int t = 0; t < SEQ; ++t) { const size_t row = (size_t)(b * SEQ + t);
            const u32x4 u0 = *(const u32x4*)(U + row * 1024 + g * 16), u1 = *(const u32x4*)(U + row * 1024 + g * 16 + 8);
            float u[16] = {bf_lo(u0.x), bf_hi(u0.x), bf_lo(u0.y), bf_hi(u0.y), bf_lo(u0.z), bf_hi(u0.z), bf_lo(u0.w), bf_hi(u0.w),
                           bf_lo(u1.x), bf_hi(u1.x), bf_lo(u1.y), bf_hi(u1.y), bf_lo(u1.z), bf_hi(u1.z), bf_lo(u1.w), bf_hi(u1.w)};
            float bur = 0.f, bui = 0.f;
#pragma unroll
            for (int c = 0; c < 16; ++c) { bur += u[c] * bb[c][0]; bui += u[c] * bb[c][1]; }
            const float nr = ab[0] * hr - ab[1] * hi + bur, ni = ab[0] * hi + ab[1] * hr + bui; hr = nr; hi = ni;
            float zo = 0.f;
#pragma unroll
            for (int c = 0; c < 16; ++c) { const float y = wave_sum(hr * cre[c] - hi * cim[c]) + dsk[c] * u[c]; const float z = gelu_tanh(y); zo = (lane == c) ? z : zo; }
            if (lane < 16) Z[row * 1024 + g * 16 + lane] = f2bf(zo); }
    }
}
__device__ __forceinline__ void ffn_fix_panel(const float* hf, const float* hl, bf16* ACT, const float* cw, const float* cb, int pm, int tid) {
    if ((pm & 7) == 0) return;
    for (int idx = tid; idx < 2 * DFF; idx += 512) { const int j = idx % DFF, rr = idx / DFF;
        float o[2];
#pragma unroll
        for (int bj = 0; bj < 2; ++bj) { const int col = bj * DFF + j;
            const float l0 = hl[((size_t)((pm - 1) * 2 + 0) * 2 + bj) * DFF + j], l1 = hl[((size_t)((pm - 1) * 2 + 1) * 2 + bj) * DFF + j];
            const float f0 = hf[((size_t)(pm * 2 + 0) * 2 + bj) * DFF + j], f1 = hf[((size_t)(pm * 2 + 1) * 2 + bj) * DFF + j];
            const float um2 = rr == 0 ? l0 : l1, um1 = rr == 0 ? l1 : f0, u0 = rr == 0 ? f0 : f1;
            o[bj] = cb[col] + cw[col] * um2 + cw[DFF2 + col] * um1 + cw[2 * DFF2 + col] * u0; }
        ACT[(size_t)(pm * 256 + rr) * DFF + j] = f2bf(gelu_tanh(o[0]) * o[1]); }
}

typedef short s16x4 __attribute__((ext_vector_type(4)));
typedef short bf16x8v __attribute__((ext_vector_type(8)));
typedef float f32x16 __attribute__((ext_vector_type(16)));
__device__ __forceinline__ unsigned offb(unsigned row, unsigned ch) { return 256u * row + 16u * (ch ^ (((row & 3u) << 2) | ((row >> 2) & 3u))); }
constexpr int ATT_TILE_BYTES = 64 * 256, ATT_BUF_BYTES = 2 * ATT_TILE_BYTES;
__device__ __forceinline__ bf16x8v cat8(const s16x4 a, const s16x4 b) { return (bf16x8v){a[0], a[1], a[2], a[3], b[0], b[1], b[2], b[3]}; }

template <int MODE>
__device__ __forceinline__ void phase_attn(KP kp0, int kwave_, LAS unsigned char* lds, int o_idx) { KPREF(P, kp0); PHASE_IDS();
    constexpr int NKS = MODE == 0 ? 8 : 4;
    constexpr int NDT = MODE == 0 ? 4 : 2;
    constexpr int NH = 1;
    const bf16* Q = (const bf16*)(P.ws + WS_Q); const bf16* K = (const bf16*)(P.ws + WS_K); const bf16* V = (const bf16*)(P.ws + WS_V); bf16* MIX = (bf16*)(P.ws + WS_MIX);
    const int r = lane & 31, hh = lane >> 5, q4 = (lane & 15) >> 2, p4 = lane & 3, blk = (lane >> 4) & 1;
    unsigned kaddr[NKS], vaddr[2][NDT];
    { const unsigned x = ((r & 3u) << 2) | ((r >> 2) & 3u);
#pragma unroll
      for (int s = 0; s < NKS; ++s) kaddr[s] = 256u * r + 16u * (((unsigned)(2 * s + hh)) ^ x);
#pragma unroll
      for (int t = 0; t < 2; ++t)
#pragma unroll
        for (int c = 0; c < NDT; ++c) { const unsigned row = 8u * t + 4u * hh + q4, ch = 4u * c + 2u * blk + (p4 >> 1);
            vaddr[t][c] = 256u * row + 16u * (ch ^ (((row & 3u) << 2) | ((row >> 2) & 3u))) + 8u * (p4 & 1); } }
    const int nunits = MODE == 0 ? 256 : 512;
    for (int unit = bx; unit < nunits; unit += G) {
        int b, head0, q0, kt0, kt1; size_t kvbase; int kvpitch; unsigned kx = 0u;
        if (MODE == 0) { const int qb = 7 - (unit >> 5), bh = unit & 31; b = bh >> 3; head0 = bh & 7; q0 = qb * 256; kt0 = qb >= 2 ? 4 * (qb - 2) : 0; kt1 = qb * 4 + 3; kvbase = (size_t)b * SEQ * 1024 + head0 * 128; kvpitch = 1024; }
        else { b = unit >> 7; const int kvh = (unit >> 6) & 1; kx = 128u * kvh; q0 = (unit & 63) * 32; head0 = 8 * kvh + wave; kt0 = (q0 >= 127 ? q0 - 127 : 0) >> 6; kt1 = (q0 + 31) >> 6; kvbase = (size_t)b * SEQ * 128; kvpitch = 128; }
        const int tq = MODE == 0 ? q0 + 16 * (r & 15) + 2 * wave + (r >> 4) : q0 + r;
        const size_t qrow = (size_t)b * SEQ + tq;
        bf16x8v qf[NH][NKS];
#pragma unroll
        for (int hd = 0; hd < NH; ++hd)
#pragma unroll
            for (int s = 0; s < NKS; ++s) qf[hd][s] = *(const bf16x8v*)(Q + qrow * 1024 + (MODE == 0 ? head0 * 128 : (head0 + hd) * 64) + 16 * s + 8 * hh);
        f32x16 O[NH][NDT]; float m[NH], l[NH];
#pragma unroll
        for (int hd = 0; hd < NH; ++hd) { m[hd] = -1e30f; l[hd] = 0.f;
#pragma unroll
            for (int c = 0; c < NDT; ++c)
#pragma unroll
                for (int i = 0; i < 16; ++i) O[hd][c][i] = 0.f; }
        const int srow = tid >> 4, sch = tid & 15;
        const unsigned soff0 = offb(srow, sch), soff1 = offb(srow + 32, sch);
        u32x4 kreg[2], vreg[2];
        { const size_t g0 = kvbase + (size_t)(kt0 * 64 + srow) * kvpitch + sch * 8, g1 = g0 + (size_t)32 * kvpitch;
          kreg[0] = *(const u32x4*)(K + g0); kreg[1] = *(const u32x4*)(K + g1); vreg[0] = *(const u32x4*)(V + g0); vreg[1] = *(const u32x4*)(V + g1); }
        __syncthreads();
        *(LAS u32x4*)(lds + soff0) = kreg[0]; *(LAS u32x4*)(lds + soff1) = kreg[1];
        *(LAS u32x4*)(lds + ATT_TILE_BYTES + soff0) = vreg[0]; *(LAS u32x4*)(lds + ATT_TILE_BYTES + soff1) = vreg[1];
        __syncthreads();
        for (int kt = kt0; kt <= kt1; ++kt) {
            const int cur = (kt - kt0) & 1;
            LAS unsigned char* kb_ = lds + cur * ATT_BUF_BYTES; LAS unsigned char* vb_ = kb_ + ATT_TILE_BYTES;
            if (kt < kt1) { const size_t g0 = kvbase + (size_t)((kt + 1) * 64 + srow) * kvpitch + sch * 8, g1 = g0 + (size_t)32 * kvpitch;
                kreg[0] = *(const u32x4*)(K + g0); kreg[1] = *(const u32x4*)(K + g1); vreg[0] = *(const u32x4*)(V + g0); vreg[1] = *(const u32x4*)(V + g1); }
            {
                const int dq = tq - 64 * kt - 4 * hh;
#pragma unroll
                for (int hd = 0; hd < NH; ++hd) {
                    f32x16 S[2];
#pragma unroll
                    for (int kb = 0; kb < 2; ++kb) {
#pragma unroll
                        for (int i = 0; i < 16; ++i) S[kb][i] = 0.f;
#pragma unroll
                        for (int s = 0; s < NKS; ++s) { const bf16x8v kf = *(const LAS bf16x8v*)(kb_ + (kaddr[s] ^ kx) + kb * 8192); S[kb] = __builtin_amdgcn_mfma_f32_32x32x16_bf16(kf, qf[hd][s], S[kb], 0, 0, 0); }
                    }
                    float w[2][16]; float tmax = -INFINITY;
#pragma unroll
                    for (int kb = 0; kb < 2; ++kb)
#pragma unroll
                        for (int i = 0; i < 16; ++i) { const int d = dq - (kb * 32 + (i & 3) + 8 * (i >> 2));
                            if (MODE == 0) { const int cnt = (d <= 128 ? 1 : 0) + (((d & 3) == 0 && d <= 512) ? 1 : 0) + ((d & 15) == 0 ? 1 : 0); w[kb][i] = (d >= 0) ? (float)cnt : 0.f; }
                            else w[kb][i] = (d >= 0 && d <= 127) ? 1.f : 0.f;
                            S[kb][i] = (w[kb][i] > 0.f) ? S[kb][i] : -INFINITY; tmax = fmaxf(tmax, S[kb][i]); }
                    tmax = fmaxf(tmax, __shfl_xor(tmax, 32));
                    const float mn = fmaxf(m[hd], tmax), corr = __builtin_amdgcn_exp2f(m[hd] - mn); m[hd] = mn;
                    float ps = 0.f;
#pragma unroll
                    for (int kb = 0; kb < 2; ++kb)
#pragma unroll
                        for (int i = 0; i < 16; ++i) { const float pv = w[kb][i] * __builtin_amdgcn_exp2f(S[kb][i] - mn); S[kb][i] = pv; ps += pv; }
                    l[hd] = l[hd] * corr + ps;
#pragma unroll
                    for (int c = 0; c < NDT; ++c)
#pragma unroll
                        for (int i = 0; i < 16; ++i) O[hd][c][i] *= corr;
#pragma unroll
                    for (int kb = 0; kb < 2; ++kb)
#pragma unroll
                        for (int s2 = 0; s2 < 2; ++s2) {
                            bf16x8v pf; { const unsigned a0 = cvt_pk_bf16(S[kb][8 * s2 + 0], S[kb][8 * s2 + 1]), a1 = cvt_pk_bf16(S[kb][8 * s2 + 2], S[kb][8 * s2 + 3]),
                                                         a2 = cvt_pk_bf16(S[kb][8 * s2 + 4], S[kb][8 * s2 + 5]), a3 = cvt_pk_bf16(S[kb][8 * s2 + 6], S[kb][8 * s2 + 7]);
                                pf = __builtin_bit_cast(bf16x8v, (u32x4){a0, a1, a2, a3}); }
#pragma unroll
                            for (int c = 0; c < NDT; ++c) {
                                const s16x4 v0 = __builtin_amdgcn_ds_read_tr16_b64_v4i16((LAS s16x4*)(vb_ + (vaddr[0][c] ^ kx) + 256 * (32 * kb + 16 * s2)));
                                const s16x4 v1 = __builtin_amdgcn_ds_read_tr16_b64_v4i16((LAS s16x4*)(vb_ + (vaddr[1][c] ^ kx) + 256 * (32 * kb + 16 * s2)));
                                O[hd][c] = __builtin_amdgcn_mfma_f32_32x32x16_bf16(cat8(v0, v1), pf, O[hd][c], 0, 0, 0); }
                        }
                }
            }
            if (kt < kt1) { LAS unsigned char* nb_ = lds + (cur ^ 1) * ATT_BUF_BYTES;
                *(LAS u32x4*)(nb_ + soff0) = kreg[0]; *(LAS u32x4*)(nb_ + soff1) = kreg[1];
                *(LAS u32x4*)(nb_ + ATT_TILE_BYTES + soff0) = vreg[0]; *(LAS u32x4*)(nb_ + ATT_TILE_BYTES + soff1) = vreg[1]; }
            __syncthreads();
        }
        if (MODE == 0 && kt0 > 0) {
            LAS unsigned char* pk = lds + wave * 16384; LAS unsigned char* pv = pk + 8192;
            const int nfar = 4 * kt0;
            for (int s = 0; s * 16 < nfar; ++s) {
#pragma unroll
                for (int jh = 0; jh < 2; ++jh) { u32x4 kf[4], vf[4];
#pragma unroll
                    for (int j = 0; j < 4; ++j) { const int row = (lane >> 4) + 4 * (4 * jh + j), keypos = 2 * wave + (row >> 4) + 16 * (16 * s + (row & 15)); const size_t g0 = kvbase + (size_t)keypos * kvpitch + (lane & 15) * 8;
                        kf[j] = *(const u32x4*)(K + g0); vf[j] = *(const u32x4*)(V + g0); }
#pragma unroll
                    for (int j = 0; j < 4; ++j) { const unsigned so = offb((lane >> 4) + 4 * (4 * jh + j), lane & 15); *(LAS u32x4*)(pk + so) = kf[j]; *(LAS u32x4*)(pv + so) = vf[j]; } }
                f32x16 S;
#pragma unroll
                for (int i = 0; i < 16; ++i) S[i] = 0.f;
#pragma unroll
                for (int s8 = 0; s8 < NKS; ++s8) { const bf16x8v kfr = *(const LAS bf16x8v*)(pk + kaddr[s8]); S = __builtin_amdgcn_mfma_f32_32x32x16_bf16(kfr, qf[0][s8], S, 0, 0, 0); }
                float tmax = -INFINITY;
#pragma unroll
                for (int i = 0; i < 16; ++i) { const bool ok = (i >> 3) == (r >> 4); S[i] = ok ? S[i] : -INFINITY; tmax = fmaxf(tmax, S[i]); }
                tmax = fmaxf(tmax, __shfl_xor(tmax, 32));
                const float mn = fmaxf(m[0], tmax), corr = __builtin_amdgcn_exp2f(m[0] - mn); m[0] = mn;
                float ps = 0.f;
#pragma unroll
                for (int i = 0; i < 16; ++i) { const float pvv = __builtin_amdgcn_exp2f(S[i] - mn); S[i] = pvv; ps += pvv; }
                l[0] = l[0] * corr + ps;
#pragma unroll
                for (int c = 0; c < NDT; ++c)
#pragma unroll
                    for (int i = 0; i < 16; ++i) O[0][c][i] *= corr;
#pragma unroll
                for (int s2 = 0; s2 < 2; ++s2) {
                    bf16x8v pf; { const unsigned a0 = cvt_pk_bf16(S[8 * s2 + 0], S[8 * s2 + 1]), a1 = cvt_pk_bf16(S[8 * s2 + 2], S[8 * s2 + 3]), a2 = cvt_pk_bf16(S[8 * s2 + 4], S[8 * s2 + 5]), a3 = cvt_pk_bf16(S[8 * s2 + 6], S[8 * s2 + 7]);
                        pf = __builtin_bit_cast(bf16x8v, (u32x4){a0, a1, a2, a3}); }
#pragma unroll
                    for (int c = 0; c < NDT; ++c) {
                        const s16x4 v0 = __builtin_amdgcn_ds_read_tr16_b64_v4i16((LAS s16x4*)(pv + vaddr[0][c] + 256 * (16 * s2)));
                        const s16x4 v1 = __builtin_amdgcn_ds_read_tr16_b64_v4i16((LAS s16x4*)(pv + vaddr[1][c] + 256 * (16 * s2)));
                        O[0][c] = __builtin_amdgcn_mfma_f32_32x32x16_bf16(cat8(v0, v1), pf, O[0][c], 0, 0, 0); }
                }
            }
        }
#pragma unroll
        for (int hd = 0; hd < NH; ++hd) {
            float lt = l[hd] + __shfl_xor(l[hd], 32);
            if (MODE == 1) lt += __builtin_amdgcn_exp2f(P.in[I_OD_SINKS][o_idx * 16 + head0 + hd] * LOG2E - m[hd]);
            const float inv = 1.0f / lt;
            bf16* orow = MIX + qrow * 2048 + (MODE == 0 ? head0 * 128 : (head0 + hd) * 64);
#pragma unroll
            for (int c = 0; c < NDT; ++c)
#pragma unroll
                for (int g4 = 0; g4 < 4; ++g4) { u32x2 o; o.x = cvt_pk_bf16(O[hd][c][4 * g4 + 0] * inv, O[hd][c][4 * g4 + 1] * inv); o.y = cvt_pk_bf16(O[hd][c][4 * g4 + 2] * inv, O[hd][c][4 * g4 + 3] * inv);
                    *(u32x2*)(orow + 32 * c + 8 * g4 + 4 * hh) = o; }
        }
    }
    __syncthreads();
}
__device__ __forceinline__ void phase_s5(KP kp0, int kwave_, LAS unsigned char* lds, int o_idx) { KPREF(P, kp0); PHASE_IDS();
    const bf16* Ug = (const bf16*)(P.ws + WS_XB); bf16* Z = (bf16*)(P.ws + WS_YB);
    constexpr int UP = 1296;
    LAS unsigned char* uc = lds; LAS float* eL = (LAS float*)(lds + 64 * UP);
    const int r = lane & 31, hh = lane >> 5;
    for (int bg = bx; bg < 256; bg += G) { const int b = bg >> 6, g = bg & 63, og = o_idx * 64 + g;
        const bf16* TT = (const bf16*)(P.ws + WS_S5TT) + (size_t)og * 512 * 640; const bf16* T2 = (const bf16*)(P.ws + WS_S5T2) + (size_t)og * 128 * 512;
        __syncthreads();
        { const int row = tid >> 3, piece = tid & 7; const bf16* src = Ug + ((size_t)g * MT + (size_t)b * SEQ + 32 * row) * 16 + piece * 64;
#pragma unroll
          for (int q = 0; q < 8; ++q) *(LAS u32x4*)(uc + row * UP + (piece * 8 + q) * 16) = *(const u32x4*)(src + q * 8); }
        __syncthreads();
        {
            const int rt = wave & 1, ct = wave >> 1; f32x16 acc;
#pragma unroll
            for (int i = 0; i < 16; ++i) acc[i] = 0.f;
            const bf16* bp = T2 + (size_t)(32 * ct + r) * 512 + 8 * hh;
#pragma unroll 8
            for (int s = 0; s < 32; ++s) { const bf16x8v bf = *(const bf16x8v*)(bp + 16 * s); const bf16x8v af = *(const LAS bf16x8v*)(uc + (32 * rt + r) * UP + 32 * s + 16 * hh);
                acc = __builtin_amdgcn_mfma_f32_32x32x16_bf16(af, bf, acc, 0, 0, 0); }
#pragma unroll
            for (int i = 0; i < 16; ++i) eL[(32 * rt + (i & 3) + 8 * (i >> 2) + 4 * hh) * 128 + 32 * ct + r] = acc[i];
        }
        __syncthreads();
        if (wave == 0) { const f32x2 a32 = ((const f32x2*)(P.ws + WS_S5A32))[og * 64 + lane]; float hr = 0.f, hi = 0.f;
            for (int ch = 0; ch < 64; ++ch) { *(LAS unsigned short*)(uc + ch * UP + 1024 + lane * 2) = f2bf(hr); *(LAS unsigned short*)(uc + ch * UP + 1152 + lane * 2) = f2bf(hi);
                const float er = eL[ch * 128 + lane], ei = eL[ch * 128 + 64 + lane]; const float nr = a32[0] * hr - a32[1] * hi + er, ni = a32[0] * hi + a32[1] * hr + ei; hr = nr; hi = ni; } }
        __syncthreads();
        const float dsk = P.in[I_OD_D][o_idx * 1024 + g * 16 + (r & 15)];
#pragma unroll
        for (int cti = 0; cti < 2; ++cti) { const int ct = wave + 8 * cti; f32x16 acc0, acc1;
#pragma unroll
            for (int i = 0; i < 16; ++i) { acc0[i] = 0.f; acc1[i] = 0.f; }
            const bf16* bp = TT + (size_t)(32 * ct + r) * 640 + 8 * hh;
#pragma unroll 8
            for (int s = 0; s < 40; ++s) { const bf16x8v bf = *(const bf16x8v*)(bp + 16 * s);
                const bf16x8v a0 = *(const LAS bf16x8v*)(uc + r * UP + 32 * s + 16 * hh), a1 = *(const LAS bf16x8v*)(uc + (32 + r) * UP + 32 * s + 16 * hh);
                acc0 = __builtin_amdgcn_mfma_f32_32x32x16_bf16(a0, bf, acc0, 0, 0, 0); acc1 = __builtin_amdgcn_mfma_f32_32x32x16_bf16(a1, bf, acc1, 0, 0, 0); }
            const int n = 32 * ct + r, j = n >> 4, cp = n & 15;
#pragma unroll
            for (int rt = 0; rt < 2; ++rt)
#pragma unroll
                for (int i = 0; i < 16; ++i) { const int ch = 32 * rt + (i & 3) + 8 * (i >> 2) + 4 * hh; const float y = (rt ? acc1[i] : acc0[i]) + dsk * bf2f(*(const LAS unsigned short*)(uc + ch * UP + n * 2));
                    Z[((size_t)b * SEQ + 32 * ch + j) * 1024 + g * 16 + cp] = f2bf(gelu_tanh(y)); }
        }
    }
}

__device__ __forceinline__ void phase_lru(KP kp0, int kwave_, LAS unsigned char* lds, int e) { KPREF(P, kp0); PHASE_IDS();
    const bf16* XB = (const bf16*)(P.ws + WS_XB); const bf16* YB = (const bf16*)(P.ws + WS_YB); bf16* MIX = (bf16*)(P.ws + WS_MIX);
    LAS unsigned char* xcL = lds;
    LAS float* aL = (LAS float*)(lds + 69632); LAS float* bL = (LAS float*)(lds + 86016);
    LAS float* sA = (LAS float*)(lds + 102400); LAS float* sB = (LAS float*)(lds + 104448);
    LAS float* carry = (LAS float*)(lds + 106496);
    const int c16 = lane & 15, kq = lane >> 4, cg = tid & 15, rg = tid >> 4;
    for (int item = bx; item < 256; item += G) { const int b = item >> 6, blk = (item >> 3) & 7, oct = item & 7, ch0 = blk * 128 + oct * 16;
        float cw[4][8], cb[8];
#pragma unroll
        for (int q = 0; q < 8; ++q) { cb[q] = P.in[I_EV_CONV_B][e * 1024 + blk * 128 + cg * 8 + q];
#pragma unroll
            for (int i = 0; i < 4; ++i) cw[i][q] = P.in[I_EV_CONV_W][(size_t)(e * 4 + i) * 1024 + blk * 128 + cg * 8 + q]; }
        bf16x8v bfr[4], bfi[4];
        { const bf16* wg = (const bf16*)(P.ws + WS_WGATE) + ((size_t)(e * 8 + blk) * 256 + oct * 16 + c16) * 128 + 8 * kq;
#pragma unroll
          for (int s = 0; s < 4; ++s) { bfr[s] = *(const bf16x8v*)(wg + 32 * s); bfi[s] = *(const bf16x8v*)(wg + 128 * 128 + 32 * s); } }
        const float gab = P.in[I_EV_GA_B][e * 1024 + ch0 + c16], gxb = P.in[I_EV_GX_B][e * 1024 + ch0 + c16];
        const float sp8 = -8.0f * log1pf(expf(-P.in[I_EV_LAMBDA][e * 1024 + ch0 + c16]));
        if (tid < 16) carry[tid] = 0.f;
        for (int tc = 0; tc < 8; ++tc) { const int t0 = tc * 256;
            __syncthreads();
            {
                u32x4 xin[11];
#pragma unroll
                for (int i = 0; i < 11; ++i) { const int tt = t0 + 8 * rg - 3 + i;
                    xin[i] = (tt >= 0) ? *(const u32x4*)(XB + (size_t)(b * SEQ + tt) * 1024 + blk * 128 + cg * 8) : (u32x4){0u, 0u, 0u, 0u}; }
#pragma unroll
                for (int j = 0; j < 8; ++j) { float o[8];
#pragma unroll
                    for (int q = 0; q < 8; ++q) o[q] = cb[q];
#pragma unroll
                    for (int i = 0; i < 4; ++i) { const u32x4 x = xin[j + i];
                        o[0] += cw[i][0] * bf_lo(x.x); o[1] += cw[i][1] * bf_hi(x.x); o[2] += cw[i][2] * bf_lo(x.y); o[3] += cw[i][3] * bf_hi(x.y);
                        o[4] += cw[i][4] * bf_lo(x.z); o[5] += cw[i][5] * bf_hi(x.z); o[6] += cw[i][6] * bf_lo(x.w); o[7] += cw[i][7] * bf_hi(x.w); }
                    u32x4 w; w.x = cvt_pk_bf16(o[0], o[1]); w.y = cvt_pk_bf16(o[2], o[3]); w.z = cvt_pk_bf16(o[4], o[5]); w.w = cvt_pk_bf16(o[6], o[7]);
                    *(LAS u32x4*)(xcL + (8 * rg + j) * 272 + cg * 16) = w; }
            }
            __syncthreads();
#pragma unroll
            for (int rb = 0; rb < 2; ++rb) { const int row0 = 32 * wave + 16 * rb;
                f32x4 accr = {0.f, 0.f, 0.f, 0.f}, acci = {0.f, 0.f, 0.f, 0.f};
#pragma unroll
                for (int s = 0; s < 4; ++s) { const bf16x8v af = *(const LAS bf16x8v*)(xcL + (row0 + c16) * 272 + 64 * s + 16 * kq);
                    accr = __builtin_amdgcn_mfma_f32_16x16x32_bf16(af, bfr[s], accr, 0, 0, 0); acci = __builtin_amdgcn_mfma_f32_16x16x32_bf16(af, bfi[s], acci, 0, 0, 0); }
#pragma unroll
                for (int i = 0; i < 4; ++i) { const int row = row0 + 4 * kq + i;
                    const float rr = 1.0f / (1.0f + __expf(-(accr[i] + gab))), ig = 1.0f / (1.0f + __expf(-(acci[i] + gxb)));
                    const float a = __expf(sp8 * rr), mult = sqrtf(fmaxf(1.0f - a * a, 0.f));
                    const float xv = bf2f(*(const LAS unsigned short*)(xcL + row * 272 + (oct * 16 + c16) * 2));
                    aL[row * 16 + c16] = a; bL[row * 16 + c16] = mult * ig * xv; }
            }
            __syncthreads();
            float av[8], bv[8], A = 1.f, B = 0.f;
#pragma unroll
            for (int i = 0; i < 8; ++i) { av[i] = aL[(8 * rg + i) * 16 + cg]; bv[i] = bL[(8 * rg + i) * 16 + cg]; B = av[i] * B + bv[i]; A *= av[i]; }
            sA[rg * 16 + cg] = A; sB[rg * 16 + cg] = B;
            __syncthreads();
            float h = carry[cg];
            for (int j = 0; j < rg; ++j) h = sA[j * 16 + cg] * h + sB[j * 16 + cg];
#pragma unroll
            for (int i = 0; i < 8; ++i) { h = av[i] * h + bv[i]; const size_t row = (size_t)(b * SEQ + t0 + 8 * rg + i);
                MIX[row * 2048 + 1024 + ch0 + cg] = f2bf(h * bf2f(YB[row * 1024 + ch0 + cg])); }
            __syncthreads();
            if (rg == 31) carry[cg] = h;
        }
    }
}

constexpr int N_PHASES = 2 + 11 * NLAYER + 1;
#ifndef NREP_G
#define NREP_G 1
#endif
#ifndef NREP_M
#define NREP_M 1
#endif
#ifndef NREP_MB
#define NREP_MB 1
#endif
#ifndef NREP_BAR
#define NREP_BAR 1
#endif
#ifndef NREP_E
#define NREP_E 1
#endif
#ifndef NREP_P
#define NREP_P 1
#endif
#ifndef MK_ONE_LAUNCH
#define MK_ONE_LAUNCH 1
#endif
__global__ void __launch_bounds__(512, 2) fwd(Params P) {
    extern __shared__ __attribute__((aligned(16))) unsigned char lds_raw[];
    LAS unsigned char* lds = (LAS unsigned char*)lds_raw;
    const int kwave = __builtin_amdgcn_readfirstlane((int)threadIdx.x >> 6);
    for (int u = threadIdx.x; u < (LDS_BYTES - LDSCTL_OFF) / 4; u += 512) ((LAS unsigned*)(lds + LDSCTL_OFF))[u] = 0u;
    __syncthreads();
    const KP kp = (KP)__builtin_amdgcn_kernarg_segment_ptr();
    const int ph_lo = kp->lo, ph_hi = kp->hi;
    unsigned* barw = (unsigned*)(kp->ws + WS_CTL) + CW_BAR + kp->li * XCD_BAR_WORDS;
    XcdBarrier bar; bar.bar = barw; bar.x = 0; bar.w0 = 0u; bar.st = nullptr;
    if (ph_hi - ph_lo > 1) bar = xcd_barrier_post(barw, (volatile LAS unsigned*)(lds + LDSCTL_OFF + 64));
    bar.w0 = (kwave == 0) ? 1u : 0u;
#define RUN(p) (ph_lo <= (p) && (p) < ph_hi)
#define SEAM(p) do { if (RUN(p) && RUN((p) + 1)) for (int rb_ = 0; rb_ < NREP_BAR; ++rb_) xcd_barrier(bar); } while (0)

    if (RUN(0)) for (int rep = 0; rep < NREP_P; ++rep) phase_ada(kp, kwave, lds);
    SEAM(0);
    if (RUN(1)) for (int rep = 0; rep < NREP_P; ++rep) phase_prep(kp, kwave, lds);
    SEAM(1);
    for (int l = 0; l < NLAYER; ++l) {
        const int pb = 2 + 11 * l, e = l >> 1; const bool odd = (l & 1) != 0;
        if (RUN(pb + 0) && l == 0) for (int rep = 0; rep < NREP_E; ++rep) phase_norm0(kp, kwave);
        if (l == 0) SEAM(pb + 0);
        if (RUN(pb + 1)) for (int rep = 0; rep < NREP_G; ++rep) { KPREF(P, kp); const int kwave_ = kwave; PHASE_IDS(); const bf16* H = (const bf16*)(P.ws + WS_H); bf16* Qb = (bf16*)(P.ws + WS_Q);
            if (!odd) { pg8::Gemm g{H, (const bf16*)(P.ws + WS_W_EVIN) + (size_t)e * EVEN_IN * DM, MT, EVEN_IN, DM}; pg8::StaticOrder S; S.init(MT, EVEN_IN, G, bx);
                pg8::EpiEvenIn E{Qb, (const float*)(P.ws + WS_COSA), (const float*)(P.ws + WS_SINA), QSCALE_A, (const float*)(P.ws + WS_SS) + (size_t)(2 * l) * MT * 32, (const float*)(P.ws + WS_CVEC) + CV_EVIN + (size_t)e * 4 * EVEN_IN, (LAS float*)(lds + RING_BYTES + 6144)};
                pg8::gemm_phase<pg8::EpiEvenIn, pg8::StaticOrder, true, true>(lds, g, S, E, tid); }
            else { pg8::Gemm g{H, (const bf16*)(P.ws + WS_W_ODIN) + (size_t)e * ODD_IN * DM, MT, ODD_IN, DM}; pg8::StaticOrder S; S.init(MT, ODD_IN, G, bx);
                pg8::EpiOddIn E{Qb, (bf16*)(P.ws + WS_K), (bf16*)(P.ws + WS_V), (bf16*)(P.ws + WS_XB), (const float*)(P.ws + WS_COSC), (const float*)(P.ws + WS_SINC), QSCALE_C, (const float*)(P.ws + WS_SS) + (size_t)(2 * l) * MT * 32, (const float*)(P.ws + WS_CVEC) + CV_ODIN + (size_t)e * 4 * ODD_IN, (LAS float*)(lds + RING_BYTES + 6144)};
                pg8::gemm_phase<pg8::EpiOddIn, pg8::StaticOrder, true, true>(lds, g, S, E, tid); }
        }
        SEAM(pb + 1);
        if (RUN(pb + 2)) for (int rep = 0; rep < NREP_M; ++rep) { if (!odd) phase_attn<0>(kp, kwave, lds, 0); else phase_attn<1>(kp, kwave, lds, e); }
        if (RUN(pb + 3)) for (int rep = 0; rep < (odd ? NREP_MB : 1); ++rep) { if (!odd) phase_lru(kp, kwave, lds, e); else phase_s5(kp, kwave, lds, e); }
        SEAM(pb + 3);
        if (RUN(pb + 4)) {
            if (odd) for (int rep = 0; rep < NREP_G; ++rep) { KPREF(P, kp); const int kwave_ = kwave; PHASE_IDS(); const bf16* YBb = (const bf16*)(P.ws + WS_YB); bf16* MIX = (bf16*)(P.ws + WS_MIX); pg8::Gemm g{YBb, (const bf16*)(P.ws + WS_W_GLU) + (size_t)e * 1024 * 1024, MT, 1024, 1024}; pg8::StaticOrder S; S.init(MT, 1024, G, bx);
                pg8::EpiGlu E{YBb, MIX, P.in[I_OD_GLU_B] + e * 1024};
                pg8::gemm_phase<pg8::EpiGlu, pg8::StaticOrder, true, true>(lds, g, S, E, tid); }
        }
        if (odd) SEAM(pb + 4);
        if (RUN(pb + 6)) for (int rep = 0; rep < NREP_G; ++rep) { KPREF(P, kp); const int kwave_ = kwave; PHASE_IDS(); const bf16* MIX = (const bf16*)(P.ws + WS_MIX); const float* mod = (const float*)(P.ws + WS_MOD);
            const bf16* W = odd ? (const bf16*)(P.ws + WS_W_ODOUT) + (size_t)e * DM * DM : (const bf16*)(P.ws + WS_W_EVOUT) + (size_t)e * DM * DM;
            pg8::Gemm g{MIX, W, MT, DM, DM}; pg8::StaticOrder S; S.init(MT, DM, G, bx);
            pg8::EpiResid E{l == 0 ? P.in[I_X] : P.out, rep + 1 < NREP_G ? (float*)(P.ws + 710 * MiB) : P.out, mod + (size_t)l * 4 * 12288 + 2 * DM, rep + 1 < NREP_G ? nullptr : (bf16*)(P.ws + WS_H), P.in[I_NORM_FFN] + l * DM, mod + (size_t)l * 4 * 12288 + 4 * DM, (float*)(P.ws + WS_SS) + (size_t)(2 * l + 1) * MT * 32};
            pg8::gemm_phase<pg8::EpiResid, pg8::StaticOrder, true, true>(lds, g, S, E, tid);
        }
        SEAM(pb + 6);
        if (RUN(pb + 8)) for (int rep = 0; rep < NREP_G; ++rep) { KPREF(P, kp); const int kwave_ = kwave; PHASE_IDS(); const bf16* H = (const bf16*)(P.ws + WS_H);
            pg8::Gemm g{H, (const bf16*)(P.ws + WS_W_FFIN) + (size_t)l * DFF2 * DM, MT, DFF2, DM}; pg8::StaticOrder S; S.init(MT, DFF2, G, bx);
            pg8::EpiFfnIn E{(bf16*)(P.ws + WS_ACT), (float*)(P.ws + WS_HALO_F), (float*)(P.ws + WS_HALO_L), P.in[I_FFN_CONV_W] + (size_t)l * 3 * DFF2, P.in[I_FFN_CONV_B] + (size_t)l * DFF2, (LAS float*)(lds + RING_BYTES), (const float*)(P.ws + WS_SS) + (size_t)(2 * l + 1) * MT * 32, (const float*)(P.ws + WS_CVEC) + CV_FFIN + (size_t)l * 4 * DFF2};
            pg8::gemm_phase<pg8::EpiFfnIn, pg8::StaticOrder, true, true>(lds, g, S, E, tid);
        }
        SEAM(pb + 8);
        if (RUN(pb + 10)) for (int rep = 0; rep < NREP_G; ++rep) { KPREF(P, kp); const int kwave_ = kwave; PHASE_IDS(); const bf16* ACT = (const bf16*)(P.ws + WS_ACT); const float* mod = (const float*)(P.ws + WS_MOD);
            pg8::Gemm g{ACT, (const bf16*)(P.ws + WS_W_FFOUT) + (size_t)l * DM * DFF, MT, DM, DFF}; pg8::StaticOrder S; S.init(MT, DM, G, bx);
            { pg8::Unit fu; int lastpm = -1; for (int i = 0; S.next(i, fu); ++i) if (fu.pm != lastpm) { lastpm = fu.pm;
                ffn_fix_panel((const float*)(P.ws + WS_HALO_F), (const float*)(P.ws + WS_HALO_L), (bf16*)(P.ws + WS_ACT), P.in[I_FFN_CONV_W] + (size_t)l * 3 * DFF2, P.in[I_FFN_CONV_B] + (size_t)l * DFF2, fu.pm, tid); }
              asm volatile("s_waitcnt vmcnt(0)" ::: "memory"); __syncthreads(); }
            pg8::EpiResid E{P.out, rep + 1 < NREP_G ? (float*)(P.ws + 710 * MiB) : P.out, mod + (size_t)l * 4 * 12288 + 5 * DM, (rep + 1 < NREP_G || l == NLAYER - 1) ? nullptr : (bf16*)(P.ws + WS_H), P.in[I_NORM_MIX] + (l + 1 < NLAYER ? l + 1 : l) * DM, mod + (size_t)(l + 1 < NLAYER ? l + 1 : l) * 4 * 12288 + DM, (float*)(P.ws + WS_SS) + (size_t)(2 * l + 2) * MT * 32};
            pg8::gemm_phase<pg8::EpiResid, pg8::StaticOrder, true, true>(lds, g, S, E, tid);
        }
        SEAM(pb + 10);
    }
    if (RUN(N_PHASES - 1)) phase_final(kp, kwave);
#undef RUN
#undef SEAM
}

extern "C" void kernel_launch(void* const* d_in, const int* in_sizes, int n_in, void* d_out, int out_size, void* d_ws, size_t ws_size, hipStream_t stream) {
    static int grid = 0;
    if (grid == 0) {
        if (n_in != N_INPUTS || out_size != MT * DM || ws_size < WS_END) { fprintf(stderr, "kernel_launch: unexpected shapes: n_in %d out %d ws %zu (need %zu)\n", n_in, out_size, ws_size, (size_t)WS_END); grid = -1; return; }
        int dev = 0, cus = 0, per_cu = 0;
        if (hipGetDevice(&dev) != hipSuccess || hipDeviceGetAttribute(&cus, hipDeviceAttributeMultiprocessorCount, dev) != hipSuccess) { grid = -1; return; }
        if (hipFuncSetAttribute((const void*)fwd, hipFuncAttributeMaxDynamicSharedMemorySize, LDS_BYTES) != hipSuccess) { fprintf(stderr, "kernel_launch: hipFuncSetAttribute failed\n"); grid = -1; return; }
        if (hipOccupancyMaxActiveBlocksPerMultiprocessor(&per_cu, (const void*)fwd, 512, LDS_BYTES) != hipSuccess || per_cu < 1) fprintf(stderr, "kernel_launch: occupancy query says %d\n", per_cu);
        (void)hipGetLastError();
        grid = cus;
    }
    if (grid < 0) return;
    if (hipMemsetAsync((char*)d_ws + WS_CTL, 0, CTL_ZERO_BYTES, stream) != hipSuccess) return;
    Params p{};
    for (int i = 0; i < N_INPUTS; ++i) p.in[i] = (const float*)d_in[i];
    p.out = (float*)d_out; p.ws = (unsigned char*)d_ws; p.pad = 0;
#if MK_ONE_LAUNCH
    p.lo = 0; p.hi = N_PHASES; p.li = 0;
    hipLaunchKernelGGL(fwd, dim3(grid), dim3(512), LDS_BYTES, stream, p);
#else
    for (int ph = 0; ph < N_PHASES; ++ph) { p.lo = ph; p.hi = ph + 1; p.li = 0; hipLaunchKernelGGL(fwd, dim3(grid), dim3(512), LDS_BYTES, stream, p); }
#endif
    const hipError_t le = hipPeekAtLastError();
    if (le != hipSuccess) fprintf(stderr, "kernel_launch: launch failed: %s\n", hipGetErrorName(le));
}
```

Before: 4.011 ms.

## Defer per-layer weight conversion into idle tail workgroups of earlier GEMM phases

Weight transpose/bf16 conversion jobs, which previously ran all at once in the prep phase, are now split per layer. Only layer 0's share plus a reduced portion of later layers runs up front. The remaining tiles are processed by workgroups that sit idle after finishing earlier GEMM phases, and the cvec reduction moves to just before the layer that needs it. The change also batches epilogue global loads (cos/sin, residual, Z) two rows at a time to raise memory-level parallelism, and uses nontemporal loads/stores in the conversion. Correctness depends on the tail work completing before each layer's weights are consumed, and the hard-coded split counts tie the scheme to a 256-workgroup grid.

```diff
diff --git a/kernel.hip b/kernel.hip
--- a/kernel.hip
+++ b/kernel.hip
@@ -19,8 +19,8 @@
 
 struct StaticOrder {
     int nM, nN, nwg, G, c;
-    __host__ __device__ void init(int M, int N, int G_, int c_) { nM = M / BM; nN = N / BM; nwg = nM * nN; G = G_; c = c_; }
-    __host__ __device__ bool next(int i, Unit& u) const {
+    __host__ __device__ __forceinline__ void init(int M, int N, int G_, int c_) { nM = M / BM; nN = N / BM; nwg = nM * nN; G = G_; c = c_; }
+    __host__ __device__ __forceinline__ bool next(int i, Unit& u) const {
         const long L = (long)i * G + c; if (L >= nwg) return false;
         int wgid = (int)L; { const int q = nwg / NXCD, r = nwg % NXCD, xcd = wgid % NXCD, off = wgid / NXCD; wgid = (xcd < r ? xcd * (q + 1) : r * (q + 1) + (xcd - r) * q) + off; }
         const int nig = WGM * nN, gid = wgid / nig, fm = gid * WGM, gsz = (nM - fm) < WGM ? (nM - fm) : WGM;
@@ -80,15 +80,20 @@
             bf16_t* dst = Q + (size_t)(u.pn >> 2) * (8u << 20); const float sc = (u.pn < 4) ? qscale : 1.0f;
             const int head = (u.pn & 3) * 2 + (wc >> 1), i0 = (wc & 1) * 32 + 8 * fq;
 #pragma unroll
-            for (int ai = 0; ai < 2; ++ai)
-#pragma unroll
-                for (int m = 0; m < 4; ++m) { const int row = row0 + ai * HALF + m * 16; const float rrm = rtab[wr * 64 + ai * HALF + m * 16 + fr];
-                    const f32x4 c0 = *(const f32x4*)(cosT + (size_t)row * 64 + i0), c1 = *(const f32x4*)(cosT + (size_t)row * 64 + i0 + 4);
-                    const f32x4 s0 = *(const f32x4*)(sinT + (size_t)row * 64 + i0), s1 = *(const f32x4*)(sinT + (size_t)row * 64 + i0 + 4);
+            for (int ai = 0; ai < 2; ++ai) {
+#pragma unroll
+              for (int mh = 0; mh < 2; ++mh) {
+                f32x4 cs[2][4];
+#pragma unroll
+                for (int m2 = 0; m2 < 2; ++m2) { const int m = m2; const size_t tr = (size_t)(row0 + ai * HALF + (2 * mh + m2) * 16) * 64 + i0;
+                    cs[m][0] = *(const f32x4*)(cosT + tr); cs[m][1] = *(const f32x4*)(cosT + tr + 4); cs[m][2] = *(const f32x4*)(sinT + tr); cs[m][3] = *(const f32x4*)(sinT + tr + 4); }
+#pragma unroll
+                for (int m2 = 0; m2 < 2; ++m2) { const int m = 2 * mh + m2; const int row = row0 + ai * HALF + m * 16; const float rrm = rtab[wr * 64 + ai * HALF + m * 16 + fr];
+                    const f32x4 c0 = cs[m2][0], c1 = cs[m2][1], s0 = cs[m2][2], s1 = cs[m2][3];
                     const f32x4 a0 = acc[ai][0][m][0] * rrm + cv4[0][0], a1 = acc[ai][0][m][1] * rrm + cv4[0][1], b0 = acc[ai][1][m][0] * rrm + cv4[1][0], b1 = acc[ai][1][m][1] * rrm + cv4[1][1];
                     const f32x4 o10 = (a0 * c0 - b0 * s0) * sc, o11 = (a1 * c1 - b1 * s1) * sc, o20 = (b0 * c0 + a0 * s0) * sc, o21 = (b1 * c1 + a1 * s1) * sc;
                     bf16_t* rp = dst + (size_t)row * 1024 + head * 128 + i0;
-                    *(u32x4*)(rp) = pack8(o10, o11); *(u32x4*)(rp + 64) = pack8(o20, o21); }
+                    *(u32x4*)(rp) = pack8(o10, o11); *(u32x4*)(rp + 64) = pack8(o20, o21); } } }
         } else {
             const int sel = (u.pn - 8) >> 2; bf16_t* dst = Q + (size_t)(u.pn >> 2) * (8u << 20); const int col0 = (u.pn & 3) * 256 + wc * 32 + 8 * fq;
 #pragma unroll
@@ -118,15 +123,20 @@
             const bool isq = u.pn < 4; const float sc = isq ? qscale : 1.0f;
             bf16_t* dst = isq ? Q + (u.pn * 4 + wc) * 64 : K + wc * 64; const int pitch = isq ? 1024 : 128;
 #pragma unroll
-            for (int ai = 0; ai < 2; ++ai)
-#pragma unroll
-                for (int m = 0; m < 4; ++m) { const int row = row0 + ai * HALF + m * 16; const float rrm = rtab[wr * 64 + ai * HALF + m * 16 + fr];
-                    const f32x4 c0 = *(const f32x4*)(cosT + (size_t)row * 32 + 8 * fq), c1 = *(const f32x4*)(cosT + (size_t)row * 32 + 8 * fq + 4);
-                    const f32x4 s0 = *(const f32x4*)(sinT + (size_t)row * 32 + 8 * fq), s1 = *(const f32x4*)(sinT + (size_t)row * 32 + 8 * fq + 4);
+            for (int ai = 0; ai < 2; ++ai) {
+#pragma unroll
+              for (int mh = 0; mh < 2; ++mh) {
+                f32x4 cs[2][4];
+#pragma unroll
+                for (int m2 = 0; m2 < 2; ++m2) { const int m = m2; const size_t tr = (size_t)(row0 + ai * HALF + (2 * mh + m2) * 16) * 32 + 8 * fq;
+                    cs[m][0] = *(const f32x4*)(cosT + tr); cs[m][1] = *(const f32x4*)(cosT + tr + 4); cs[m][2] = *(const f32x4*)(sinT + tr); cs[m][3] = *(const f32x4*)(sinT + tr + 4); }
+#pragma unroll
+                for (int m2 = 0; m2 < 2; ++m2) { const int m = 2 * mh + m2; const int row = row0 + ai * HALF + m * 16; const float rrm = rtab[wr * 64 + ai * HALF + m * 16 + fr];
+                    const f32x4 c0 = cs[m2][0], c1 = cs[m2][1], s0 = cs[m2][2], s1 = cs[m2][3];
                     const f32x4 a0 = acc[ai][0][m][0] * rrm + cv4[0][0], a1 = acc[ai][0][m][1] * rrm + cv4[0][1], b0 = acc[ai][1][m][0] * rrm + cv4[1][0], b1 = acc[ai][1][m][1] * rrm + cv4[1][1];
                     const f32x4 o10 = (a0 * c0 - b0 * s0) * sc, o11 = (a1 * c1 - b1 * s1) * sc, o20 = (b0 * c0 + a0 * s0) * sc, o21 = (b1 * c1 + a1 * s1) * sc;
                     bf16_t* rp = dst + (size_t)row * pitch + 8 * fq;
-                    *(u32x4*)(rp) = pack8(o10, o11); *(u32x4*)(rp + 32) = pack8(o20, o21); }
+                    *(u32x4*)(rp) = pack8(o10, o11); *(u32x4*)(rp + 32) = pack8(o20, o21); } } }
         } else if (u.pn == 4) {
 #pragma unroll
             for (int ai = 0; ai < 2; ++ai)
@@ -158,17 +168,26 @@
             for (int n = 0; n < 2; ++n) { gv[bj][n] = *(const f32x4*)(gp + bj * HALF + n * 4);
                 an[bj][n] = Hn ? *(const f32x4*)(gn + col0 + bj * HALF + n * 4) * (1.0f + *(const f32x4*)(scn + (size_t)(u.pm >> 3) * 12288 + col0 + bj * HALF + n * 4)) : (f32x4){0.f, 0.f, 0.f, 0.f}; }
 #pragma unroll
-        for (int ai = 0; ai < 2; ++ai)
-#pragma unroll
-            for (int m = 0; m < 4; ++m) { const int row = row0 + ai * HALF + m * 16; const size_t off = (size_t)row * 2048 + col0; float s2 = 0.f;
-#pragma unroll
-                for (int bj = 0; bj < 2; ++bj) { const f32x4 b0 = *(const f32x4*)(base + off + bj * HALF), b1 = *(const f32x4*)(base + off + bj * HALF + 4);
-                    const f32x4 o0 = b0 + gv[bj][0] * acc[ai][bj][m][0], o1 = b1 + gv[bj][1] * acc[ai][bj][m][1];
+        for (int ai = 0; ai < 2; ++ai) {
+#pragma unroll
+          for (int mh = 0; mh < 2; ++mh) {
+            f32x4 bs[2][2][2];
+#pragma unroll
+            for (int m2 = 0; m2 < 2; ++m2) { const size_t off = (size_t)(row0 + ai * HALF + (2 * mh + m2) * 16) * 2048 + col0;
+#pragma unroll
+                for (int bj = 0; bj < 2; ++bj) { bs[m2][bj][0] = *(const f32x4*)(base + off + bj * HALF); bs[m2][bj][1] = *(const f32x4*)(base + off + bj * HALF + 4); } }
+#pragma unroll
+            for (int m2 = 0; m2 < 2; ++m2) { const int m = 2 * mh + m2; const int row = row0 + ai * HALF + m * 16; const size_t off = (size_t)row * 2048 + col0; float s2 = 0.f;
+#pragma unroll
+                for (int bj = 0; bj < 2; ++bj) {
+                    const f32x4 o0 = bs[m2][bj][0] + gv[bj][0] * acc[ai][bj][m][0], o1 = bs[m2][bj][1] + gv[bj][1] * acc[ai][bj][m][1];
                     *(f32x4*)(out + off + bj * HALF) = o0; *(f32x4*)(out + off + bj * HALF + 4) = o1;
                     if (Hn) { s2 += ((o0[0] * o0[0] + o0[1] * o0[1]) + (o0[2] * o0[2] + o0[3] * o0[3])) + ((o1[0] * o1[0] + o1[1] * o1[1]) + (o1[2] * o1[2] + o1[3] * o1[3]));
                         *(u32x4*)(Hn + off + bj * HALF) = pack8(o0 * an[bj][0], o1 * an[bj][1]); } }
                 if (Hn) { s2 += __shfl_xor(s2, 16); s2 += __shfl_xor(s2, 32); if (fq == 0) ssn[(size_t)row * 32 + u.pn * 4 + wc] = s2; }
             }
+          }
+        }
     }
 };
 
@@ -183,16 +202,23 @@
 #pragma unroll
             for (int n = 0; n < 2; ++n) bv[bj][n] = *(const f32x4*)(gb + col0 + bj * HALF + 4 * n);
 #pragma unroll
-        for (int ai = 0; ai < 2; ++ai)
-#pragma unroll
-            for (int m = 0; m < 4; ++m) { const size_t row = (size_t)(row0 + ai * HALF + m * 16);
-#pragma unroll
-                for (int bj = 0; bj < 2; ++bj) { const u32x4 zr = *(const u32x4*)(Z + row * 1024 + col0 + bj * HALF);
+        for (int ai = 0; ai < 2; ++ai) {
+#pragma unroll
+          for (int mh = 0; mh < 2; ++mh) {
+            u32x4 zq[2][2];
+#pragma unroll
+            for (int m2 = 0; m2 < 2; ++m2)
+#pragma unroll
+                for (int bj = 0; bj < 2; ++bj) zq[m2][bj] = *(const u32x4*)(Z + (size_t)(row0 + ai * HALF + (2 * mh + m2) * 16) * 1024 + col0 + bj * HALF);
+#pragma unroll
+            for (int m2 = 0; m2 < 2; ++m2) { const int m = 2 * mh + m2; const size_t row = (size_t)(row0 + ai * HALF + m * 16);
+#pragma unroll
+                for (int bj = 0; bj < 2; ++bj) { const u32x4 zr = zq[m2][bj];
                     const f32x4 v0 = acc[ai][bj][m][0] + bv[bj][0], v1 = acc[ai][bj][m][1] + bv[bj][1];
                     const f32x4 z0 = (f32x4){bf_lo(zr.x), bf_hi(zr.x), bf_lo(zr.y), bf_hi(zr.y)}, z1 = (f32x4){bf_lo(zr.z), bf_hi(zr.z), bf_lo(zr.w), bf_hi(zr.w)};
                     const f32x4 o0 = (f32x4){z0[0] * sigmoidf_fast(v0[0]), z0[1] * sigmoidf_fast(v0[1]), z0[2] * sigmoidf_fast(v0[2]), z0[3] * sigmoidf_fast(v0[3])};
                     const f32x4 o1 = (f32x4){z1[0] * sigmoidf_fast(v1[0]), z1[1] * sigmoidf_fast(v1[1]), z1[2] * sigmoidf_fast(v1[2]), z1[3] * sigmoidf_fast(v1[3])};
-                    *(u32x4*)(MIX + row * 2048 + 1024 + col0 + bj * HALF) = pack8(o0, o1); } }
+                    *(u32x4*)(MIX + row * 2048 + 1024 + col0 + bj * HALF) = pack8(o0, o1); } } } }
     }
 };
 
@@ -436,6 +462,10 @@
 typedef const __attribute__((address_space(4))) Params* KP;
 #define KPREF(P, kp0) KP kp_ = (kp0); asm volatile("" : "+s"(kp_)); const __attribute__((address_space(4))) Params& P = *kp_
 #define PHASE_IDS() int tid; asm volatile("v_mbcnt_lo_u32_b32 %0, -1, 0\n\tv_mbcnt_hi_u32_b32 %0, -1, %0" : "=v"(tid)); tid += kwave_ * 64;     const int lane = tid & 63, wave = __builtin_amdgcn_readfirstlane(tid >> 6); int bx = blockIdx.x; asm volatile("" : "+s"(bx)); const int G = gridDim.x; (void)lane; (void)wave; (void)G
+#define FRESH_IDS() int ftid; asm volatile("v_mbcnt_lo_u32_b32 %0, -1, 0\n\tv_mbcnt_hi_u32_b32 %0, -1, %0" : "=v"(ftid)); const int flane = ftid, fwave = kwave; ftid += kwave * 64; int fbx = blockIdx.x; asm volatile("" : "+s"(fbx)); (void)flane; (void)fwave
+#ifndef TAIL_INPROJ
+#define TAIL_INPROJ 1
+#endif
 #define XB_TMO      128
 #define XB_XCNT(j)  (256  + 64 * (j))
 #define XB_XSUB(j)  (1280 + 64 * (j))
@@ -589,12 +619,9 @@
         }
         __syncthreads();
     }
-    if (bx >= 192 || G < 256) for (int og = (G < 256 ? bx : bx - 192); og < 128; og += (G < 256 ? G : 64)) s5_pre(kp0, lds, og, tid);
-}
-
-__constant__ int TRJOBS[7][8] = {
-    {I_EV_W_IN, 2048, 5120, 2, 1, 12, CV_EVIN, 0}, {I_EV_W_OUT, 2048, 2048, 2, 0, 52, -1, 0}, {I_OD_W_IN, 2048, 2304, 2, 2, 68, CV_ODIN, 1}, {I_OD_W_OUT, 2048, 2048, 2, 0, 86, -1, 0},
-    {I_OD_GLU_W, 1024, 1024, 2, 0, 102, -1, 0}, {I_FFN_W_IN, 2048, 11008, 4, 3, 106, CV_FFIN, 2}, {I_FFN_W_OUT, 5504, 2048, 4, 0, 278, -1, 0} };
+    if (bx >= 192 || G < 256) for (int og = (G < 256 ? bx : bx - 192); og < (G == 256 ? 64 : 128); og += (G < 256 ? G : 64)) s5_pre(kp0, lds, og, tid);
+}
+
 __device__ __forceinline__ int cmap(int type, int n) {
     if (type == 1) { if (n >= 2048) return n; const int tile = n >> 8, j = n & 255, bj = j >> 7, jj = j & 127; return tile * 256 + (jj >> 6) * 128 + bj * 64 + (jj & 63); }
     if (type == 2) {
@@ -608,42 +635,65 @@
 __device__ __forceinline__ void tr_item(const float* W, int K, int N, bf16* WT, int k0, int c0a, int c0b, int dstr0, LAS float* scr, int lane, float* cv, const float* sh) {
     const int csrc = ((lane & 8) ? c0b : c0a) + (lane & 7) * 4, cl = (lane & 15) * 4;
 #pragma unroll
-    for (int i = 0; i < 16; ++i) { const int kk = 4 * i + (lane >> 4); const f32x4 v = *(const f32x4*)(W + (size_t)(k0 + kk) * N + csrc);
+    for (int i = 0; i < 16; ++i) { const int kk = 4 * i + (lane >> 4); const f32x4 v = __builtin_nontemporal_load((const f32x4*)(W + (size_t)(k0 + kk) * N + csrc));
         LAS float* d = scr + kk * 65 + cl; d[0] = v[0]; d[1] = v[1]; d[2] = v[2]; d[3] = v[3]; }
     LDS_WAIT(); asm volatile("" ::: "memory");
     const int c = lane & 7;
 #pragma unroll
     for (int j = 0; j < 8; ++j) { const int n = (lane >> 3) + 8 * j; const LAS float* s = scr + (8 * c) * 65 + n;
         u32x4 o; o.x = cvt_pk_bf16(s[0 * 65], s[1 * 65]); o.y = cvt_pk_bf16(s[2 * 65], s[3 * 65]); o.z = cvt_pk_bf16(s[4 * 65], s[5 * 65]); o.w = cvt_pk_bf16(s[6 * 65], s[7 * 65]);
-        *(u32x4*)(WT + (size_t)(dstr0 + n) * K + k0 + 8 * c) = o; }
+        __builtin_nontemporal_store(o, (u32x4*)(WT + (size_t)(dstr0 + n) * K + k0 + 8 * c)); }
     if (cv) { float a0 = 0.f, a1 = 0.f, a2 = 0.f, a3 = 0.f;
 #pragma unroll 16
         for (int k = 0; k < 64; ++k) { const float w = scr[k * 65 + lane]; a0 += sh[k0 + k] * w; a1 += sh[12288 + k0 + k] * w; a2 += sh[2 * 12288 + k0 + k] * w; a3 += sh[3 * 12288 + k0 + k] * w; }
         cv[dstr0 + lane] = a0; cv[N + dstr0 + lane] = a1; cv[2 * N + dstr0 + lane] = a2; cv[3 * N + dstr0 + lane] = a3; }
     LDS_WAIT(); asm volatile("" ::: "memory");
 }
-__device__ __forceinline__ void phase_prep(KP kp0, int kwave_, LAS unsigned char* lds) { KPREF(P, kp0); PHASE_IDS();
+constexpr int CONV_EVEN = 11872, CONV_ODD = 10688;
+__device__ __forceinline__ int conv_total(int L) { return (L & 1) ? CONV_ODD : CONV_EVEN; }
+__device__ __forceinline__ void conv_item(KP kp0, int L, int idx, LAS float* scr, int lane) { KPREF(P, kp0);
+    const float* mod = (const float*)(P.ws + WS_MOD) + (size_t)L * 4 * 12288; float* cvpart = (float*)(P.ws + WS_CVPART);
+    const int e = L >> 1; const bool odd = (L & 1) != 0;
+    int r = idx, in_idx, K, N, ctype = 0, cvo = -1; size_t wsoff; const float* sh = mod; size_t li_off;
+    const int n_in = odd ? 1152 : 2560, n_aux = odd ? 256 : 32;
+    if (r < n_in) { in_idx = odd ? I_OD_W_IN : I_EV_W_IN; K = 2048; N = odd ? ODD_IN : EVEN_IN; ctype = odd ? 2 : 1; wsoff = odd ? WS_W_ODIN : WS_W_EVIN; cvo = odd ? CV_ODIN + e * 4 * ODD_IN : CV_EVIN + e * 4 * EVEN_IN; li_off = (size_t)e * K * N; }
+    else if ((r -= n_in) < n_aux) {
+        if (!odd) { const int mat = r >> 1, kb = r & 1, gate = mat & 1, eb = e * 8 + (mat >> 1);
+#pragma unroll
+            for (int nb = 0; nb < 2; ++nb)
+                tr_item(P.in[gate ? I_EV_GX_W : I_EV_GA_W] + (size_t)eb * 16384, 128, 128, (bf16*)(P.ws + WS_WGATE) + ((size_t)eb * 256 + gate * 128) * 128, 64 * kb, 64 * nb, 64 * nb + 32, 64 * nb, scr, lane, nullptr, nullptr);
+            return; }
+        in_idx = I_OD_GLU_W; K = 1024; N = 1024; wsoff = WS_W_GLU; li_off = (size_t)e * K * N; }
+    else if ((r -= n_aux) < 1024) { in_idx = odd ? I_OD_W_OUT : I_EV_W_OUT; K = 2048; N = 2048; wsoff = odd ? WS_W_ODOUT : WS_W_EVOUT; li_off = (size_t)e * K * N; }
+    else if ((r -= 1024) < 5504) { in_idx = I_FFN_W_IN; K = 2048; N = DFF2; ctype = 3; wsoff = WS_W_FFIN; cvo = CV_FFIN + L * 4 * DFF2; sh = mod + 3 * DM; li_off = (size_t)L * K * N; }
+    else { r -= 5504; in_idx = I_FFN_W_OUT; K = DFF; N = 2048; wsoff = WS_W_FFOUT; li_off = (size_t)L * K * N; }
+    const int nblk = N / 64, kb = r / nblk, nb = r % nblk;
+    tr_item(P.in[in_idx] + li_off, K, N, (bf16*)(P.ws + wsoff) + li_off, 64 * kb, cmap(ctype, 64 * nb), cmap(ctype, 64 * nb + 32), 64 * nb, scr, lane,
+            cvo >= 0 ? cvpart + ((size_t)kb * CV_TOTAL + cvo) : nullptr, sh);
+}
+__device__ __forceinline__ void conv_range(KP kp0, LAS unsigned char* lds, int L, int first, int last, int rank, int nranks, int wave, int lane) {
     LAS float* scr = (LAS float*)(lds + wave * 16640);
-    const int gw = bx * 8 + wave, NGW = G * 8;
-    const float* mod = (const float*)(P.ws + WS_MOD); float* cvpart = (float*)(P.ws + WS_CVPART);
-    int total = 0;
-#pragma unroll
-    for (int q = 0; q < 7; ++q) total += TRJOBS[q][3] * (TRJOBS[q][1] / 64) * (TRJOBS[q][2] / 64);
-    for (int it = gw; it < total; it += NGW) {
-        int r = it, j = 0;
-#pragma unroll
-        for (int q = 0; q < 6; ++q) { const int cnt = TRJOBS[q][3] * (TRJOBS[q][1] / 64) * (TRJOBS[q][2] / 64); if (j == q && r >= cnt) { r -= cnt; j = q + 1; } }
-        const int K = TRJOBS[j][1], N = TRJOBS[j][2], per = (K / 64) * (N / 64), li = r / per, rr = r % per, nblk = N / 64, kb = rr / nblk, nb = rr % nblk, cvo = TRJOBS[j][6], sel = TRJOBS[j][7];
-        const float* src = P.in[TRJOBS[j][0]] + (size_t)li * K * N;
-        bf16* dst = (bf16*)(P.ws + (size_t)TRJOBS[j][5] * MiB) + (size_t)li * K * N;
-        const int layer = sel == 0 ? 2 * li : (sel == 1 ? 2 * li + 1 : li);
-        tr_item(src, K, N, dst, 64 * kb, cmap(TRJOBS[j][4], 64 * nb), cmap(TRJOBS[j][4], 64 * nb + 32), 64 * nb, scr, lane,
-                cvo >= 0 ? cvpart + ((size_t)kb * CV_TOTAL + cvo + (size_t)li * 4 * N) : nullptr, mod + (size_t)layer * 4 * 12288 + (sel == 2 ? 3 * DM : 0));
-    }
-    for (int it = gw; it < 64; it += NGW) { const int mat = it >> 1, kb = it & 1, gate = mat & 1, eb = mat >> 1;
-#pragma unroll
-        for (int nb = 0; nb < 2; ++nb)
-            tr_item(P.in[gate ? I_EV_GX_W : I_EV_GA_W] + (size_t)eb * 16384, 128, 128, (bf16*)(P.ws + WS_WGATE) + ((size_t)eb * 256 + gate * 128) * 128, 64 * kb, 64 * nb, 64 * nb + 32, 64 * nb, scr, lane, nullptr, nullptr); }
+    for (int it = first + rank * 8 + wave; it < last; it += nranks * 8) conv_item(kp0, L, it, scr, lane);
+}
+__device__ __forceinline__ void cvec_reduce(KP kp0, int L, int bx, int G, int tid) { KPREF(P, kp0);
+    const float* cvpart = (const float*)(P.ws + WS_CVPART); float* cvec = (float*)(P.ws + WS_CVEC);
+    const int e = L >> 1, n_in = (L & 1) ? 4 * ODD_IN : 4 * EVEN_IN, o_in = (L & 1) ? CV_ODIN + e * 4 * ODD_IN : CV_EVIN + e * 4 * EVEN_IN, o_ff = CV_FFIN + L * 4 * DFF2;
+    for (int i = bx * 512 + tid; i < n_in + 4 * DFF2; i += G * 512) { const int off = i < n_in ? o_in + i : o_ff + (i - n_in); float v[32];
+#pragma unroll
+        for (int kb = 0; kb < 32; ++kb) v[kb] = cvpart[(size_t)kb * CV_TOTAL + off];
+        float s = 0.f;
+#pragma unroll
+        for (int kb = 0; kb < 32; ++kb) s += v[kb];
+        cvec[off] = s; }
+}
+__device__ __forceinline__ int conv_up(int L, bool tails) { return !tails ? conv_total(L) : (L == 0 ? CONV_EVEN : (TAIL_INPROJ ? (L == 1 ? 3776 : (L == 2 ? 1408 : 5312)) : (L == 2 ? 8064 : 6848))); }
+__device__ __forceinline__ void phase_prep(KP kp0, int kwave_, LAS unsigned char* lds, bool tails) { KPREF(P, kp0); PHASE_IDS();
+    {
+        LAS float* scr = (LAS float*)(lds + wave * 16640);
+        const int t0 = conv_up(0, tails), t1 = t0 + conv_up(1, tails), t2 = t1 + conv_up(2, tails), t3 = t2 + conv_up(3, tails);
+        for (int it = bx * 8 + wave; it < t3; it += G * 8) { const int L = it < t0 ? 0 : (it < t1 ? 1 : (it < t2 ? 2 : 3)); conv_item(kp0, L, it - (L == 0 ? 0 : (L == 1 ? t0 : (L == 2 ? t1 : t2))), scr, lane); }
+    }
+    const int gw = bx * 8 + wave, NGW = G * 8; (void)gw; (void)NGW;
     const int gt = bx * 512 + tid, NT = G * 512;
     const int* pos = (const int*)P.in[I_POS];
     float* cosA = (float*)(P.ws + WS_COSA); float* sinA = (float*)(P.ws + WS_SINA); float* cosC = (float*)(P.ws + WS_COSC); float* sinC = (float*)(P.ws + WS_SINC);
@@ -682,11 +732,7 @@
             const f32x4 y = v[j] * *(const f32x4*)(gwt + col) * (1.0f + *(const f32x4*)(sc + col));
             u32x2 w; w.x = cvt_pk_bf16(y[0], y[1]); w.y = cvt_pk_bf16(y[2], y[3]); o8[64 * j] = w; }
     }
-    { const float* cvpart = (const float*)(P.ws + WS_CVPART); float* cvec = (float*)(P.ws + WS_CVEC);
-      for (int i = bx * 512 + tid; i < CV_TOTAL; i += G * 512) { float s = 0.f;
-#pragma unroll 8
-          for (int kb = 0; kb < 32; ++kb) s += cvpart[(size_t)kb * CV_TOTAL + i];
-          cvec[i] = s; } }
+    cvec_reduce(kp0, 0, bx, G, tid);
 }
 __device__ __forceinline__ void phase_final(KP kp0, int kwave_) { KPREF(P, kp0); PHASE_IDS();
     const float* gwt = P.in[I_NORM_FINAL];
@@ -1109,6 +1155,9 @@
 #ifndef NREP_P
 #define NREP_P 1
 #endif
+#ifndef TAIL_INPROJ
+#define TAIL_INPROJ 1
+#endif
 #ifndef MK_ONE_LAUNCH
 #define MK_ONE_LAUNCH 1
 #endif
@@ -1124,12 +1173,13 @@
     XcdBarrier bar; bar.bar = barw; bar.x = 0; bar.w0 = 0u; bar.st = nullptr;
     if (ph_hi - ph_lo > 1) bar = xcd_barrier_post(barw, (volatile LAS unsigned*)(lds + LDSCTL_OFF + 64));
     bar.w0 = (kwave == 0) ? 1u : 0u;
+    const bool tails = gridDim.x == 256;
 #define RUN(p) (ph_lo <= (p) && (p) < ph_hi)
 #define SEAM(p) do { if (RUN(p) && RUN((p) + 1)) for (int rb_ = 0; rb_ < NREP_BAR; ++rb_) xcd_barrier(bar); } while (0)
 
     if (RUN(0)) for (int rep = 0; rep < NREP_P; ++rep) phase_ada(kp, kwave, lds);
     SEAM(0);
-    if (RUN(1)) for (int rep = 0; rep < NREP_P; ++rep) phase_prep(kp, kwave, lds);
+    if (RUN(1)) for (int rep = 0; rep < NREP_P; ++rep) phase_prep(kp, kwave, lds, tails);
     SEAM(1);
     for (int l = 0; l < NLAYER; ++l) {
         const int pb = 2 + 11 * l, e = l >> 1; const bool odd = (l & 1) != 0;
@@ -1138,10 +1188,16 @@
         if (RUN(pb + 1)) for (int rep = 0; rep < NREP_G; ++rep) { KPREF(P, kp); const int kwave_ = kwave; PHASE_IDS(); const bf16* H = (const bf16*)(P.ws + WS_H); bf16* Qb = (bf16*)(P.ws + WS_Q);
             if (!odd) { pg8::Gemm g{H, (const bf16*)(P.ws + WS_W_EVIN) + (size_t)e * EVEN_IN * DM, MT, EVEN_IN, DM}; pg8::StaticOrder S; S.init(MT, EVEN_IN, G, bx);
                 pg8::EpiEvenIn E{Qb, (const float*)(P.ws + WS_COSA), (const float*)(P.ws + WS_SINA), QSCALE_A, (const float*)(P.ws + WS_SS) + (size_t)(2 * l) * MT * 32, (const float*)(P.ws + WS_CVEC) + CV_EVIN + (size_t)e * 4 * EVEN_IN, (LAS float*)(lds + RING_BYTES + 6144)};
-                pg8::gemm_phase<pg8::EpiEvenIn, pg8::StaticOrder, true, true>(lds, g, S, E, tid); }
+                pg8::gemm_phase<pg8::EpiEvenIn, pg8::StaticOrder, true, true>(lds, g, S, E, tid);
+                { FRESH_IDS();
+                if (tails && rep + 1 == NREP_G && fbx >= 128) {
+                    if (l == 0) { if (TAIL_INPROJ) conv_range(kp, lds, 1, 3776, 6848, fbx - 128, 128, fwave, flane); }
+                    else if (fbx < 192) s5_pre(kp, lds, 64 + fbx - 128, ftid);
+                    else if (TAIL_INPROJ) conv_range(kp, lds, 3, 5312, 6848, fbx - 192, 64, fwave, flane); } } }
             else { pg8::Gemm g{H, (const bf16*)(P.ws + WS_W_ODIN) + (size_t)e * ODD_IN * DM, MT, ODD_IN, DM}; pg8::StaticOrder S; S.init(MT, ODD_IN, G, bx);
                 pg8::EpiOddIn E{Qb, (bf16*)(P.ws + WS_K), (bf16*)(P.ws + WS_V), (bf16*)(P.ws + WS_XB), (const float*)(P.ws + WS_COSC), (const float*)(P.ws + WS_SINC), QSCALE_C, (const float*)(P.ws + WS_SS) + (size_t)(2 * l) * MT * 32, (const float*)(P.ws + WS_CVEC) + CV_ODIN + (size_t)e * 4 * ODD_IN, (LAS float*)(lds + RING_BYTES + 6144)};
-                pg8::gemm_phase<pg8::EpiOddIn, pg8::StaticOrder, true, true>(lds, g, S, E, tid); }
+                pg8::gemm_phase<pg8::EpiOddIn, pg8::StaticOrder, true, true>(lds, g, S, E, tid);
+                { FRESH_IDS(); if (TAIL_INPROJ && tails && rep + 1 == NREP_G && l == 1 && fbx >= 32) conv_range(kp, lds, 2, 1408, 6784, fbx - 32, 224, fwave, flane); } }
         }
         SEAM(pb + 1);
         if (RUN(pb + 2)) for (int rep = 0; rep < NREP_M; ++rep) { if (!odd) phase_attn<0>(kp, kwave, lds, 0); else phase_attn<1>(kp, kwave, lds, e); }
@@ -1150,7 +1206,8 @@
         if (RUN(pb + 4)) {
             if (odd) for (int rep = 0; rep < NREP_G; ++rep) { KPREF(P, kp); const int kwave_ = kwave; PHASE_IDS(); const bf16* YBb = (const bf16*)(P.ws + WS_YB); bf16* MIX = (bf16*)(P.ws + WS_MIX); pg8::Gemm g{YBb, (const bf16*)(P.ws + WS_W_GLU) + (size_t)e * 1024 * 1024, MT, 1024, 1024}; pg8::StaticOrder S; S.init(MT, 1024, G, bx);
                 pg8::EpiGlu E{YBb, MIX, P.in[I_OD_GLU_B] + e * 1024};
-                pg8::gemm_phase<pg8::EpiGlu, pg8::StaticOrder, true, true>(lds, g, S, E, tid); }
+                pg8::gemm_phase<pg8::EpiGlu, pg8::StaticOrder, true, true>(lds, g, S, E, tid);
+                { FRESH_IDS(); if (TAIL_INPROJ && tails && rep + 1 == NREP_G && l == 1 && fbx >= 128) conv_range(kp, lds, 2, 6784, 8064, fbx - 128, 128, fwave, flane); } }
         }
         if (odd) SEAM(pb + 4);
         if (RUN(pb + 6)) for (int rep = 0; rep < NREP_G; ++rep) { KPREF(P, kp); const int kwave_ = kwave; PHASE_IDS(); const bf16* MIX = (const bf16*)(P.ws + WS_MIX); const float* mod = (const float*)(P.ws + WS_MOD);
@@ -1164,10 +1221,12 @@
             pg8::Gemm g{H, (const bf16*)(P.ws + WS_W_FFIN) + (size_t)l * DFF2 * DM, MT, DFF2, DM}; pg8::StaticOrder S; S.init(MT, DFF2, G, bx);
             pg8::EpiFfnIn E{(bf16*)(P.ws + WS_ACT), (float*)(P.ws + WS_HALO_F), (float*)(P.ws + WS_HALO_L), P.in[I_FFN_CONV_W] + (size_t)l * 3 * DFF2, P.in[I_FFN_CONV_B] + (size_t)l * DFF2, (LAS float*)(lds + RING_BYTES), (const float*)(P.ws + WS_SS) + (size_t)(2 * l + 1) * MT * 32, (const float*)(P.ws + WS_CVEC) + CV_FFIN + (size_t)l * 4 * DFF2};
             pg8::gemm_phase<pg8::EpiFfnIn, pg8::StaticOrder, true, true>(lds, g, S, E, tid);
+            { FRESH_IDS(); if (tails && rep + 1 == NREP_G && l + 1 < NLAYER && fbx >= 96) conv_range(kp, lds, l + 1, l == 1 ? 8064 : 6848, conv_total(l + 1), fbx - 96, 160, fwave, flane); }
         }
         SEAM(pb + 8);
         if (RUN(pb + 10)) for (int rep = 0; rep < NREP_G; ++rep) { KPREF(P, kp); const int kwave_ = kwave; PHASE_IDS(); const bf16* ACT = (const bf16*)(P.ws + WS_ACT); const float* mod = (const float*)(P.ws + WS_MOD);
             pg8::Gemm g{ACT, (const bf16*)(P.ws + WS_W_FFOUT) + (size_t)l * DM * DFF, MT, DM, DFF}; pg8::StaticOrder S; S.init(MT, DM, G, bx);
+            if (l + 1 < NLAYER && rep == 0) cvec_reduce(kp, l + 1, bx, G, tid);
             { pg8::Unit fu; int lastpm = -1; for (int i = 0; S.next(i, fu); ++i) if (fu.pm != lastpm) { lastpm = fu.pm;
                 ffn_fix_panel((const float*)(P.ws + WS_HALO_F), (const float*)(P.ws + WS_HALO_L), (bf16*)(P.ws + WS_ACT), P.in[I_FFN_CONV_W] + (size_t)l * 3 * DFF2, P.in[I_FFN_CONV_B] + (size_t)l * DFF2, fu.pm, tid); }
               asm volatile("s_waitcnt vmcnt(0)" ::: "memory"); __syncthreads(); }
```

New measurement: 3.950 ms. Within noise of the previous version (-1.5%).
